# Kernel optimization log

Hardware: AMD Instinct MI355X
Metric: run time of the kernel (lower is better)

## Reference

```python
"""One inference step (DEPTH interleaved layers) of a hybrid decoder trunk, for a prompt group and a sample group sharing weights.

Layer i uses token mixer (i mod 2): even layers = sliding-window GQA with learned per-head sinks and rotary positions (window 128, banded blocks); odd layers = RetNet multi-scale retention (chunkwise recurrent form). Each mixer branch is widened Mamba-style: its single combined input projection also yields a SiLU gate of the branch width that multiplies the branch output before the output projection. Sandwich RMSNorm around every sub-layer; after the sub-layer a per-layer input embedding p[i] is projected to D_MODEL, gated by sigmoid(residual @ W_gate), and added.

Inputs:
  x_prompt (BATCH, SEQ, D_MODEL), x_sample (DEC_BATCH, DEC_SEQ, D_MODEL)
  cache_k_win, cache_v_win (N_ATTN_LAYERS, DEC_BATCH, WINDOW, ATTN_KV_HEADS, ATTN_HEAD_DIM): rotated keys / values of the last WINDOW past positions
  state_ret (N_RET_LAYERS, DEC_BATCH, RET_HEADS, RET_QK_DIM, RET_V_DIM): retention recurrent state
  p_prompt (DEPTH, BATCH, SEQ, PLE_DIM), p_sample (DEPTH, DEC_BATCH, DEC_SEQ, PLE_DIM)
  weights (see setup_inputs)
Outputs (tuple):
  y_prompt (BATCH, SEQ, D_MODEL)
  y_sample (DEC_BATCH, DEC_SEQ, D_MODEL)
  k_win_prompt, v_win_prompt (N_ATTN_LAYERS, BATCH, WINDOW, ATTN_KV_HEADS, ATTN_HEAD_DIM)
  k_win_sample, v_win_sample (N_ATTN_LAYERS, DEC_BATCH, WINDOW, ATTN_KV_HEADS, ATTN_HEAD_DIM)
  ret_state_prompt (N_RET_LAYERS, BATCH, RET_HEADS, RET_QK_DIM, RET_V_DIM)
  ret_state_sample (N_RET_LAYERS, DEC_BATCH, RET_HEADS, RET_QK_DIM, RET_V_DIM)
"""
import jax, jax.numpy as jnp
from jax import lax

D_MODEL = 1024
BATCH = 4
SEQ = 4096
DEPTH = 2
DEC_BATCH = 128
DEC_SEQ = 8
PAST_LEN = 16384

N_MIXERS = 2
N_ATTN_LAYERS = (DEPTH + 1) // 2
N_RET_LAYERS = DEPTH // 2
PLE_DIM = 256
ROPE_THETA = 10000.0
NORM_EPS = 1e-6
NEG_INF = -1e30
WINDOW = 128
ATTN_HEADS = 16
ATTN_KV_HEADS = 4
ATTN_HEAD_DIM = 64
ATTN_GROUP = ATTN_HEADS // ATTN_KV_HEADS
ATTN_Q_DIM = ATTN_HEADS * ATTN_HEAD_DIM
ATTN_KV_DIM = ATTN_KV_HEADS * ATTN_HEAD_DIM
ATTN_IN_DIM = 2 * ATTN_Q_DIM + 2 * ATTN_KV_DIM
RET_HEADS = 4
RET_QK_DIM = D_MODEL // RET_HEADS
RET_V_DIM = 2 * RET_QK_DIM
RET_VW = RET_HEADS * RET_V_DIM
RET_IN_DIM = 2 * D_MODEL + 2 * RET_VW
RET_CHUNK = 128


def rms_norm(x, g):
    xf = x.astype(jnp.float32)
    y = xf * lax.rsqrt(jnp.mean(xf * xf, axis=-1, keepdims=True) + NORM_EPS)
    return (y * g.astype(jnp.float32)).astype(x.dtype)


def rope(x, pos):
    half = x.shape[-1] // 2
    inv = ROPE_THETA ** (-jnp.arange(half, dtype=jnp.float32) / half)
    ang = pos.astype(jnp.float32)[:, None] * inv[None, :]
    cos = jnp.cos(ang)[None, :, None, :]
    sin = jnp.sin(ang)[None, :, None, :]
    xf = x.astype(jnp.float32)
    x1, x2 = xf[..., :half], xf[..., half:]
    return jnp.concatenate([x1 * cos - x2 * sin, x2 * cos + x1 * sin], axis=-1).astype(x.dtype)


def sink_softmax(s, sink, mask):
    s = jnp.where(mask, s, NEG_INF)
    m = jnp.maximum(jnp.max(s, axis=-1, keepdims=True), sink)
    p = jnp.exp(s - m)
    return p / (jnp.sum(p, axis=-1, keepdims=True) + jnp.exp(sink - m))


def swa_project(h, w_in, pos):
    B, T, _ = h.shape
    z = h @ w_in
    q, k, v, g = jnp.split(z, [ATTN_Q_DIM, ATTN_Q_DIM + ATTN_KV_DIM, ATTN_Q_DIM + 2 * ATTN_KV_DIM], axis=-1)
    q = rope(q.reshape(B, T, ATTN_HEADS, ATTN_HEAD_DIM), pos)
    k = rope(k.reshape(B, T, ATTN_KV_HEADS, ATTN_HEAD_DIM), pos)
    v = v.reshape(B, T, ATTN_KV_HEADS, ATTN_HEAD_DIM)
    return q, k, v, g


def swa_prompt(h, w_in, sinks, w_out):
    B, T, _ = h.shape
    nb = T // WINDOW
    q, k, v, g = swa_project(h, w_in, jnp.arange(T))
    qb = q.reshape(B, nb, WINDOW, ATTN_KV_HEADS, ATTN_GROUP, ATTN_HEAD_DIM)
    kb = k.reshape(B, nb, WINDOW, ATTN_KV_HEADS, ATTN_HEAD_DIM)
    vb = v.reshape(B, nb, WINDOW, ATTN_KV_HEADS, ATTN_HEAD_DIM)
    kp = jnp.concatenate([jnp.zeros_like(kb[:, :1]), kb], axis=1)
    vp = jnp.concatenate([jnp.zeros_like(vb[:, :1]), vb], axis=1)
    k_band = jnp.concatenate([kp[:, :-1], kp[:, 1:]], axis=2)
    v_band = jnp.concatenate([vp[:, :-1], vp[:, 1:]], axis=2)
    s = jnp.einsum('bnqkgd,bnskd->bnkgqs', qb, k_band, preferred_element_type=jnp.float32) * (ATTN_HEAD_DIM ** -0.5)
    qi = jnp.arange(WINDOW)[:, None] + WINDOW
    kj = jnp.arange(2 * WINDOW)[None, :]
    diff = qi - kj
    band = (diff >= 0) & (diff < WINDOW)
    not_before_start = (jnp.arange(nb)[:, None, None] > 0) | (kj[None] >= WINDOW)
    mask = (band[None] & not_before_start)[None, :, None, None]
    sink = sinks.astype(jnp.float32).reshape(ATTN_KV_HEADS, ATTN_GROUP, 1, 1)
    p = sink_softmax(s, sink, mask).astype(v.dtype)
    o = jnp.einsum('bnkgqs,bnskd->bnqkgd', p, v_band).reshape(B, T, ATTN_Q_DIM)
    y = (o * jax.nn.silu(g)) @ w_out
    return y, k[:, T - WINDOW:], v[:, T - WINDOW:]


def swa_sample(h, k_buf, v_buf, w_in, sinks, w_out):
    B, L, _ = h.shape
    pos = PAST_LEN + jnp.arange(L)
    q, k, v, g = swa_project(h, w_in, pos)
    kc = jnp.concatenate([k_buf, k], axis=1)
    vc = jnp.concatenate([v_buf, v], axis=1)
    kpos = jnp.concatenate([PAST_LEN - WINDOW + jnp.arange(WINDOW), pos])
    diff = pos[:, None] - kpos[None, :]
    mask = ((diff >= 0) & (diff < WINDOW))[None, None, None]
    qg = q.reshape(B, L, ATTN_KV_HEADS, ATTN_GROUP, ATTN_HEAD_DIM)
    s = jnp.einsum('bqkgd,bskd->bkgqs', qg, kc, preferred_element_type=jnp.float32) * (ATTN_HEAD_DIM ** -0.5)
    sink = sinks.astype(jnp.float32).reshape(ATTN_KV_HEADS, ATTN_GROUP, 1, 1)
    p = sink_softmax(s, sink, mask).astype(vc.dtype)
    o = jnp.einsum('bkgqs,bskd->bqkgd', p, vc).reshape(B, L, ATTN_Q_DIM)
    y = (o * jax.nn.silu(g)) @ w_out
    return y, kc[:, -WINDOW:], vc[:, -WINDOW:]


def ret_log_gamma():
    return jnp.log1p(-(2.0 ** (-5.0 - jnp.arange(RET_HEADS, dtype=jnp.float32))))


def ret_project(h, w_in, pos):
    B, T, _ = h.shape
    z = h @ w_in
    q, k, v, g = jnp.split(z, [D_MODEL, 2 * D_MODEL, 2 * D_MODEL + RET_VW], axis=-1)
    q = rope(q.reshape(B, T, RET_HEADS, RET_QK_DIM), pos)
    k = rope(k.reshape(B, T, RET_HEADS, RET_QK_DIM), pos) * (RET_QK_DIM ** -0.5)
    v = v.reshape(B, T, RET_HEADS, RET_V_DIM)
    return q, k, v, g


def retention_chunk(state, q, k, v, lg):
    L = q.shape[1]
    q = q.astype(jnp.float32)
    k = k.astype(jnp.float32)
    v = v.astype(jnp.float32)
    idx = jnp.arange(L, dtype=jnp.float32)
    diff = idx[:, None] - idx[None, :]
    dmask = jnp.where(diff[None] >= 0, jnp.exp(jnp.maximum(diff, 0.0)[None] * lg[:, None, None]), 0.0)
    a = jnp.einsum('bqhd,bshd->bhqs', q, k) * dmask[None]
    inner = jnp.einsum('bhqs,bshe->bqhe', a, v)
    cross = jnp.einsum('bqhd,bhde->bqhe', q, state) * jnp.exp((idx + 1.0)[:, None] * lg[None])[None, :, :, None]
    k_dec = k * jnp.exp((L - 1.0 - idx)[:, None] * lg[None])[None, :, :, None]
    new_state = jnp.exp(L * lg)[None, :, None, None] * state + jnp.einsum('bshd,bshe->bhde', k_dec, v)
    return new_state, inner + cross


def ret_output(o, g, w_out, dtype):
    B, T = o.shape[0], o.shape[1]
    mu = jnp.mean(o, axis=-1, keepdims=True)
    var = jnp.mean(jnp.square(o - mu), axis=-1, keepdims=True)
    on = ((o - mu) * lax.rsqrt(var + NORM_EPS)).reshape(B, T, RET_VW).astype(dtype)
    return (on * jax.nn.silu(g)) @ w_out


def ret_prompt(h, w_in, w_out):
    B, T, _ = h.shape
    nc = T // RET_CHUNK
    q, k, v, g = ret_project(h, w_in, jnp.arange(T))
    lg = ret_log_gamma()
    to_chunks = lambda a: jnp.moveaxis(a.reshape(B, nc, RET_CHUNK, a.shape[2], a.shape[3]), 1, 0)

    def step(state, qkv):
        qc, kc, vc = qkv
        return retention_chunk(state, qc, kc, vc, lg)

    state0 = jnp.zeros((B, RET_HEADS, RET_QK_DIM, RET_V_DIM), jnp.float32)
    state, o = lax.scan(step, state0, (to_chunks(q), to_chunks(k), to_chunks(v)))
    o = jnp.moveaxis(o, 0, 1).reshape(B, T, RET_HEADS, RET_V_DIM)
    return ret_output(o, g, w_out, h.dtype), state


def ret_sample(h, state, w_in, w_out):
    L = h.shape[1]
    q, k, v, g = ret_project(h, w_in, PAST_LEN + jnp.arange(L))
    new_state, o = retention_chunk(state.astype(jnp.float32), q, k, v, ret_log_gamma())
    return ret_output(o, g, w_out, h.dtype), new_state.astype(state.dtype)


def residual_update(x, y, p, g_post, w_ple, w_gate):
    x = x + rms_norm(y, g_post)
    return x + jax.nn.sigmoid(x @ w_gate) * (p @ w_ple)


def setup_inputs(seed: int = 0) -> dict:
    key = jax.random.key(seed)
    ks = jax.random.split(key, 18)
    f32 = jnp.float32
    nrm = lambda k, shape, scale: jax.random.normal(k, shape, f32) * scale
    return {
        'x_prompt': nrm(ks[0], (BATCH, SEQ, D_MODEL), 1.0),
        'x_sample': nrm(ks[1], (DEC_BATCH, DEC_SEQ, D_MODEL), 1.0),
        'cache_k_win': nrm(ks[2], (N_ATTN_LAYERS, DEC_BATCH, WINDOW, ATTN_KV_HEADS, ATTN_HEAD_DIM), 1.0),
        'cache_v_win': nrm(ks[3], (N_ATTN_LAYERS, DEC_BATCH, WINDOW, ATTN_KV_HEADS, ATTN_HEAD_DIM), 1.0),
        'state_ret': nrm(ks[4], (N_RET_LAYERS, DEC_BATCH, RET_HEADS, RET_QK_DIM, RET_V_DIM), 0.1),
        'p_prompt': nrm(ks[5], (DEPTH, BATCH, SEQ, PLE_DIM), 1.0),
        'p_sample': nrm(ks[6], (DEPTH, DEC_BATCH, DEC_SEQ, PLE_DIM), 1.0),
        'pre_norm': 1.0 + nrm(ks[7], (DEPTH, D_MODEL), 0.1),
        'post_norm': 1.0 + nrm(ks[8], (DEPTH, D_MODEL), 0.1),
        'w_in_attn': nrm(ks[9], (N_ATTN_LAYERS, D_MODEL, ATTN_IN_DIM), D_MODEL ** -0.5),
        'attn_sinks': nrm(ks[10], (N_ATTN_LAYERS, ATTN_HEADS), 0.5),
        'w_out_attn': nrm(ks[11], (N_ATTN_LAYERS, ATTN_Q_DIM, D_MODEL), ATTN_Q_DIM ** -0.5),
        'w_in_ret': nrm(ks[12], (N_RET_LAYERS, D_MODEL, RET_IN_DIM), D_MODEL ** -0.5),
        'w_out_ret': nrm(ks[13], (N_RET_LAYERS, RET_VW, D_MODEL), RET_VW ** -0.5),
        'w_ple': nrm(ks[14], (DEPTH, PLE_DIM, D_MODEL), PLE_DIM ** -0.5),
        'w_ple_gate': nrm(ks[15], (DEPTH, D_MODEL, D_MODEL), D_MODEL ** -0.5),
    }


def reference(x_prompt, x_sample, cache_k_win, cache_v_win, state_ret, p_prompt, p_sample,
              pre_norm, post_norm, w_in_attn, attn_sinks, w_out_attn, w_in_ret, w_out_ret,
              w_ple, w_ple_gate):
    xp, xs = x_prompt, x_sample
    kwp, vwp, kws, vws, srp, srs = [], [], [], [], [], []
    for i in range(DEPTH):
        j = i // N_MIXERS
        hp = rms_norm(xp, pre_norm[i])
        hs = rms_norm(xs, pre_norm[i])
        if i % N_MIXERS == 0:
            yp, kp, vp = swa_prompt(hp, w_in_attn[j], attn_sinks[j], w_out_attn[j])
            ys, kn, vn = swa_sample(hs, cache_k_win[j], cache_v_win[j], w_in_attn[j], attn_sinks[j], w_out_attn[j])
            kwp.append(kp); vwp.append(vp); kws.append(kn); vws.append(vn)
        else:
            yp, sp = ret_prompt(hp, w_in_ret[j], w_out_ret[j])
            ys, sn = ret_sample(hs, state_ret[j], w_in_ret[j], w_out_ret[j])
            srp.append(sp.astype(state_ret.dtype)); srs.append(sn)
        xp = residual_update(xp, yp, p_prompt[i], post_norm[i], w_ple[i], w_ple_gate[i])
        xs = residual_update(xs, ys, p_sample[i], post_norm[i], w_ple[i], w_ple_gate[i])
    k_win_prompt = jnp.stack(kwp)
    v_win_prompt = jnp.stack(vwp)
    k_win_sample = jnp.stack(kws)
    v_win_sample = jnp.stack(vws)
    ret_state_prompt = jnp.stack(srp)
    ret_state_sample = jnp.stack(srs)
    return (xp, xs, k_win_prompt, v_win_prompt, k_win_sample, v_win_sample, ret_state_prompt, ret_state_sample)
```

## Files before the change

kernel.hip:

```cpp
#include <hip/hip_runtime.h>
#include <hip/hip_cooperative_groups.h>
#include <cstdio>
#include <cstdint>
namespace cg = cooperative_groups;

#define LAS __attribute__((address_space(3)))
typedef unsigned short bf16_t;
typedef short bf16x8 __attribute__((ext_vector_type(8)));
typedef float f32x4 __attribute__((ext_vector_type(4)));
typedef float f32x2 __attribute__((ext_vector_type(2)));
typedef unsigned u32x2 __attribute__((ext_vector_type(2)));
typedef unsigned u32x4 __attribute__((ext_vector_type(4)));

constexpr int MP = 16384, MS = 1024, MT = MP + MS;
constexpr int NT = 512;
#define REP_P0 1
#define REP_GIN 1
#define REP_ATT 1
#define REP_RA 1
#define REP_RS 1
#define REP_RSMP 1
#define REP_SYNC 0
#define REP_ROW 1
#define REP_GN1 1
constexpr int LDS_BYTES = 140 * 1024;
constexpr float EPS = 1e-6f;

constexpr size_t OFF_YP = 0, OFF_YS = 16777216, OFF_KWP = 17825792, OFF_VWP = 17956864, OFF_KWS = 18087936, OFF_VWS = 22282240, OFF_RSP = 26476544, OFF_RSS = 28573696;

constexpr size_t al256(size_t x) { return (x + 255) & ~(size_t)255; }
constexpr size_t WS_WT_IN_ATTN = 0;
constexpr size_t WS_WT_OUT_ATTN = WS_WT_IN_ATTN + (size_t)2560 * 1024 * 2;
constexpr size_t WS_WT_IN_RET = WS_WT_OUT_ATTN + (size_t)1024 * 1024 * 2;
constexpr size_t WS_WT_OUT_RET = WS_WT_IN_RET + (size_t)6144 * 1024 * 2;
constexpr size_t WS_WT_GATE = WS_WT_OUT_RET + (size_t)1024 * 2048 * 2;
constexpr size_t WS_WT_PLE = WS_WT_GATE + (size_t)2 * 1024 * 1024 * 2;
constexpr size_t WS_TABA = WS_WT_PLE + (size_t)2 * 1024 * 256 * 2;
constexpr size_t WS_TABR = WS_TABA + (size_t)4104 * 32 * 8;
constexpr size_t WS_H = al256(WS_TABR + (size_t)4104 * 128 * 8);
constexpr size_t WS_PB = WS_H + (size_t)MT * 1024 * 2;
constexpr size_t WS_PLE = WS_PB + (size_t)2 * MT * 256 * 2;
constexpr size_t WS_Y = WS_PLE + (size_t)MT * 1024 * 4;
constexpr size_t WS_X1 = WS_Y + (size_t)MT * 1024 * 4;
constexpr size_t WS_X2 = WS_X1 + (size_t)MT * 1024 * 4;
constexpr size_t WS_OG = WS_X2 + (size_t)MT * 1024 * 4;
constexpr size_t WS_ZQ = WS_OG + (size_t)MT * 2048 * 2;
constexpr size_t WS_ZK = WS_ZQ + (size_t)MT * 1024 * 2;
constexpr size_t WS_ZG = WS_ZK + (size_t)MT * 1024 * 2;
constexpr size_t WS_VTP = WS_ZG + (size_t)MT * 2048 * 2;
constexpr size_t WS_VTS = WS_VTP + (size_t)16 * 512 * 4096 * 2;
constexpr size_t WS_ABUF = WS_VTS + (size_t)128 * 4 * 512 * 8 * 2;
constexpr size_t WS_KDT = WS_ABUF + (size_t)512 * 128 * 128 * 2;
constexpr size_t WS_ORET = WS_KDT + (size_t)512 * 256 * 128 * 2;
constexpr size_t WS_BAR = WS_ORET + (size_t)MT * 2048 * 4;
constexpr size_t WS_END = WS_BAR + 16384;

struct Params {
    const float *x_prompt, *x_sample, *cache_k, *cache_v, *state_ret, *p_prompt, *p_sample, *pre_norm, *post_norm, *w_in_attn, *sinks, *w_out_attn, *w_in_ret, *w_out_ret, *w_ple, *w_gate;
    float* out; unsigned char* ws;
};

__device__ __forceinline__ unsigned cvt_pk_bf16(float lo, float hi) { unsigned r; asm volatile("v_cvt_pk_bf16_f32 %0, %1, %2" : "=v"(r) : "v"(lo), "v"(hi)); return r; }
__device__ __forceinline__ u32x2 pk4(f32x4 v) { u32x2 w; w.x = cvt_pk_bf16(v[0], v[1]); w.y = cvt_pk_bf16(v[2], v[3]); return w; }
__device__ __forceinline__ float bf2f(bf16_t b) { return __uint_as_float(((unsigned)b) << 16); }
__device__ __forceinline__ float bflo(unsigned w) { return __uint_as_float(w << 16); }
__device__ __forceinline__ float bfhi(unsigned w) { return __uint_as_float(w & 0xffff0000u); }
__device__ __forceinline__ float silu_f(float x) { return x / (1.f + __expf(-x)); }
__device__ __forceinline__ float sigmoid_f(float x) { return 1.f / (1.f + __expf(-x)); }
__device__ __forceinline__ float wave_sum(float v) {
#pragma unroll
    for (int o = 32; o >= 1; o >>= 1) v += __shfl_xor(v, o, 64);
    return v;
}
__device__ __forceinline__ int otid() { int t = threadIdx.x; asm volatile("" : "+v"(t)); return t; }
__device__ __forceinline__ float ret_lg(int h) { return log1pf(-exp2f(-5.f - (float)h)); }

#define XB_TMO      128
#define XB_XCNT(j)  (256  + 64 * (j))
#define XB_XSUB(j)  (1280 + 64 * (j))
#define XB_XGEN(j)  (2304 + 64 * (j))
#define XB_TOP      3328
#define XB_TOPGEN   3392
#define XCD_BAR_WORDS 3456
#define XB_SPIN_CAP (1u << 18)

__device__ __forceinline__ unsigned xb_ld(unsigned* p)              { return __hip_atomic_load(p, __ATOMIC_RELAXED, __HIP_MEMORY_SCOPE_AGENT); }
__device__ __forceinline__ unsigned xb_add(unsigned* p, unsigned v) { return __hip_atomic_fetch_add(p, v, __ATOMIC_RELAXED, __HIP_MEMORY_SCOPE_AGENT); }
__device__ __forceinline__ unsigned xb_xcc_id() { return (unsigned)__builtin_amdgcn_s_getreg((3 << 11) | 20) & 0xFu; }
#define XB_SPIN(cond, bar) do { unsigned _sp = 0; while (cond) { __builtin_amdgcn_s_sleep(1); \
    if ((++_sp & 255u) == 0u) { if (xb_ld(&(bar)[XB_TMO])) break; if (_sp > XB_SPIN_CAP) { atomicAdd(&(bar)[XB_TMO], 1u); break; } } } } while (0)

struct XcdBarrier {
    unsigned* bar; unsigned x;
    volatile LAS unsigned* st;
};

__device__ __forceinline__ XcdBarrier xcd_barrier_post(unsigned* bar, volatile LAS unsigned* st) {
    XcdBarrier b; b.bar = bar; b.x = xb_xcc_id(); b.st = st;
    if (threadIdx.x == 0) (void)xb_add(&bar[XB_XCNT(b.x)], 1u);
    return b;
}
__device__ __forceinline__ void xcd_barrier_complete(unsigned* bar, unsigned x, unsigned& nloc, unsigned& nx) {
    const unsigned G = gridDim.x * gridDim.y * gridDim.z;
    unsigned sum, cnt, mine, sp = 0u;
    for (;;) {
        sum = 0u; cnt = 0u; mine = 0u;
#pragma unroll
        for (unsigned j = 0; j < 16; ++j) { const unsigned c = xb_ld(&bar[XB_XCNT(j)]); sum += c; cnt += (c > 0u) ? 1u : 0u; mine = (j == x) ? c : mine; }
        if (sum == G) break;
        __builtin_amdgcn_s_sleep(1);
        if ((++sp & 255u) == 0u) { if (xb_ld(&bar[XB_TMO])) break; if (sp > XB_SPIN_CAP) { atomicAdd(&bar[XB_TMO], 1u); break; } }
    }
    nloc = mine > 0u ? mine : 1u; nx = cnt > 0u ? cnt : 1u;
}

__device__ __forceinline__ void xcd_barrier(const XcdBarrier& b) {
    asm volatile("s_waitcnt vmcnt(0)" ::: "memory");
    __syncthreads();
    if (threadIdx.x == 0) {
        unsigned* bar = b.bar;
        __builtin_amdgcn_s_waitcnt(0);
        unsigned nloc = b.st[0], nx = b.st[1];
        if (nloc == 0u) { xcd_barrier_complete(bar, b.x, nloc, nx); b.st[0] = nloc; b.st[1] = nx; }
        const unsigned old = xb_add(&bar[XB_XSUB(b.x)], 1u);
        const unsigned gen = old / nloc;
        if (old + 1u == (gen + 1u) * nloc) {
            __builtin_amdgcn_fence(__ATOMIC_RELEASE, "agent");
            asm volatile("s_waitcnt vmcnt(0)" ::: "memory");
            const unsigned og = xb_add(&bar[XB_TOP], 1u);
            const unsigned tg = og / nx;
            if (og + 1u == (tg + 1u) * nx) xb_add(&bar[XB_TOPGEN], 1u);
            else XB_SPIN(xb_ld(&bar[XB_TOPGEN]) == tg, bar);
            __builtin_amdgcn_fence(__ATOMIC_ACQUIRE, "agent");
            xb_add(&bar[XB_XGEN(b.x)], 1u);
            asm volatile("s_waitcnt vmcnt(0)" ::: "memory");
        } else {
            XB_SPIN(xb_ld(&bar[XB_XGEN(b.x)]) == gen, bar);
            __builtin_amdgcn_fence(__ATOMIC_ACQUIRE, "agent");
            asm volatile("s_waitcnt vmcnt(0)" ::: "memory");
        }
    }
    __syncthreads();
}

namespace pg8 {
constexpr int BM = 256, BK = 64, HALF = 128, HTB = HALF * BK * 2, STAGE_BYTES = 8 * HTB, NXCD = 8, WGM = 8;
__host__ __device__ __forceinline__ int lds_byte(int r, int c) { const int st = (r >> 4) * 2 + (c >> 5), rr = r & 15, cc = c & 31, ob = rr * 64 + cc * 2; return st * 1024 + (ob ^ (((ob >> 9) & 1) << 5)); }
__host__ __device__ __forceinline__ void stage_rc(int b, int& R, int& C) { const int st = b / 1024, sb = b % 1024, swz = sb ^ (((sb >> 9) & 1) << 5); R = (st >> 1) * 16 + swz / 64; C = (st & 1) * 32 + (swz % 64) / 2; }
struct Unit { int pm, pn; };
struct Gemm { const bf16_t* A; const bf16_t* Bt; int M, N, K; };
struct StaticOrder {
    int nM, nN, nwg, G, c;
    __host__ __device__ void init(int M, int N, int G_, int c_) { nM = M / BM; nN = N / BM; nwg = nM * nN; G = G_; c = c_; }
    __host__ __device__ bool next(int i, Unit& u) const {
        const long L = (long)i * G + c; if (L >= nwg) return false;
        int wgid = (int)L; { const int q = nwg / NXCD, r = nwg % NXCD, xcd = wgid % NXCD, off = wgid / NXCD; wgid = (xcd < r ? xcd * (q + 1) : r * (q + 1) + (xcd - r) * q) + off; }
        const int nig = WGM * nN, gid = wgid / nig, fm = gid * WGM, gsz = (nM - fm) < WGM ? (nM - fm) : WGM;
        u.pm = fm + ((wgid % nig) % gsz); u.pn = (wgid % nig) / gsz; return true;
    }
};

template <class Epi>
__device__ __forceinline__ void gemm_phase(LAS unsigned char* lds, const Gemm g, const StaticOrder& S, const Epi& E) {
    const int tid = otid(), wid = __builtin_amdgcn_readfirstlane(tid >> 6), lane = tid & 63, wr = wid >> 2, wc = wid & 3, fr = lane & 15, fq = lane >> 4;
    const int K = g.K, nt = K / BK;
    unsigned voffA[2], voffB[2];
#pragma unroll
    for (int i = 0; i < 2; ++i) { int R, C; stage_rc(tid * 16 + i * 8192, R, C); voffA[i] = (unsigned)(R * K + C) * 2u; voffB[i] = voffA[i]; }
    const size_t kstep = (size_t)(BK * 2);
    const size_t hstep = (size_t)HALF * K * 2;
    const size_t tstep = 2 * hstep;
    const unsigned ldsw = (unsigned)wid * 1024u;
    const int aoff = lds_byte(wr * 64 + fr, fq * 8), boff = lds_byte(wc * 32 + fr, fq * 8);
#define PG8_SA(b, h) (((b) * 2 + (h)) * HTB)
#define PG8_SB(b, h) ((4 + (b) * 2 + (h)) * HTB)
#define PG8_STAGE(bufoff, gbase, voff) do { _Pragma("unroll") for (int _i = 0; _i < 2; ++_i) \
        __builtin_amdgcn_global_load_lds((const unsigned*)((const char*)(gbase) + (voff)[_i]), (LAS unsigned*)(lds + (bufoff) + ldsw + _i * 8192), 16, 0, 0); } while (0)
#define PG8_LDA(dst, b, h) do { _Pragma("unroll") for (int m = 0; m < 4; ++m) _Pragma("unroll") for (int k = 0; k < 2; ++k) dst[m][k] = *(const LAS bf16x8*)(lds + PG8_SA(b, h) + aoff + m * 2048 + k * 1024); } while (0)
#define PG8_LDB(dst, b, h) do { _Pragma("unroll") for (int n = 0; n < 2; ++n) _Pragma("unroll") for (int k = 0; k < 2; ++k) dst[n][k] = *(const LAS bf16x8*)(lds + PG8_SB(b, h) + boff + n * 2048 + k * 1024); } while (0)
#define PG8_MMA(ai, bj, At, Bt) do { __builtin_amdgcn_s_setprio(1); _Pragma("unroll") for (int m = 0; m < 4; ++m) _Pragma("unroll") for (int n = 0; n < 2; ++n) _Pragma("unroll") for (int k = 0; k < 2; ++k) \
        acc[ai][bj][m][n] = __builtin_amdgcn_mfma_f32_16x16x32_bf16(Bt[n][k], At[m][k], acc[ai][bj][m][n], 0, 0, 0); __builtin_amdgcn_s_setprio(0); } while (0)
#define PG8_WAIT_V(n) asm volatile("s_waitcnt vmcnt(" #n ")" ::: "memory")
#define PG8_WAIT_L(n) asm volatile("s_waitcnt lgkmcnt(" #n ")" ::: "memory")
#define PG8_BAR __builtin_amdgcn_s_barrier()
#define PG8_SCHED __builtin_amdgcn_sched_barrier(0)
#define PG8_PTRS(u, pa, pb) do { const char* _a = (const char*)g.A + (size_t)(u).pm * tstep; const char* _b = (const char*)g.Bt + (size_t)(u).pn * tstep; if (Epi::swap(u)) { pa = _b; pb = _a; } else { pa = _a; pb = _b; } } while (0)
    Unit cur, nxt; int ui = 0;
    if (!S.next(0, cur)) return;
    f32x4 acc[2][2][4][2];
#pragma unroll
    for (int a = 0; a < 2; ++a)
#pragma unroll
        for (int b = 0; b < 2; ++b)
#pragma unroll
            for (int m = 0; m < 4; ++m)
#pragma unroll
                for (int n = 0; n < 2; ++n) acc[a][b][m][n] = (f32x4){0.f, 0.f, 0.f, 0.f};
    bf16x8 At[4][2], B0[2][2], B1[2][2];
    const char* cA; const char* cB;
    PG8_PTRS(cur, cA, cB);
    PG8_STAGE(PG8_SB(0, 0), cB, voffB); PG8_STAGE(PG8_SA(0, 0), cA, voffA); PG8_STAGE(PG8_SB(0, 1), cB + hstep, voffB); PG8_STAGE(PG8_SA(0, 1), cA + hstep, voffA);
    if (wr == 1) PG8_BAR;
    PG8_WAIT_V(4); PG8_BAR;
    PG8_STAGE(PG8_SB(1, 0), cB + kstep, voffB); PG8_STAGE(PG8_SA(1, 0), cA + kstep, voffA); PG8_STAGE(PG8_SB(1, 1), cB + hstep + kstep, voffB);
    PG8_WAIT_V(6); PG8_BAR;
    for (;;) {
        const bool has_next = S.next(ui + 1, nxt);
        const char* nA = cA; const char* nB = cB;
        if (has_next) PG8_PTRS(nxt, nA, nB);
        for (int t = 0; t < nt; t += 2) {
            const bool last = (t == nt - 2);
            const char* a1 = cA + (size_t)(t + 1) * kstep;
            const char* a2 = last ? nA : cA + (size_t)(t + 2) * kstep; const char* b2 = last ? nB : cB + (size_t)(t + 2) * kstep;
            const char* a3 = a2 + kstep; const char* b3 = b2 + kstep;
            PG8_LDB(B0, 0, 0); PG8_SCHED; PG8_LDA(At, 0, 0); PG8_STAGE(PG8_SA(1, 1), a1 + hstep, voffA);
            PG8_WAIT_L(8); PG8_BAR; PG8_WAIT_L(0); PG8_MMA(0, 0, At, B0); PG8_BAR; PG8_SCHED;
            PG8_LDB(B1, 0, 1); PG8_STAGE(PG8_SB(0, 0), b2, voffB);
            PG8_BAR; PG8_WAIT_L(0); PG8_MMA(0, 1, At, B1); PG8_BAR;
            PG8_LDA(At, 0, 1); PG8_STAGE(PG8_SA(0, 0), a2, voffA);
            PG8_BAR; PG8_WAIT_L(0); PG8_MMA(1, 0, At, B0); PG8_BAR; PG8_SCHED;
            PG8_STAGE(PG8_SB(0, 1), b2 + hstep, voffB);
            PG8_WAIT_V(6); PG8_BAR; PG8_MMA(1, 1, At, B1); PG8_BAR;
            PG8_LDB(B0, 1, 0); PG8_SCHED; PG8_LDA(At, 1, 0); PG8_STAGE(PG8_SA(0, 1), a2 + hstep, voffA);
            PG8_WAIT_L(8); PG8_BAR; PG8_WAIT_L(0); PG8_MMA(0, 0, At, B0); PG8_BAR; PG8_SCHED;
            PG8_LDB(B1, 1, 1); PG8_STAGE(PG8_SB(1, 0), b3, voffB);
            PG8_BAR; PG8_WAIT_L(0); PG8_MMA(0, 1, At, B1); PG8_BAR;
            PG8_LDA(At, 1, 1); PG8_STAGE(PG8_SA(1, 0), a3, voffA);
            PG8_BAR; PG8_WAIT_L(0); PG8_MMA(1, 0, At, B0); PG8_BAR; PG8_SCHED;
            PG8_STAGE(PG8_SB(1, 1), b3 + hstep, voffB);
            PG8_WAIT_V(6); PG8_BAR; PG8_MMA(1, 1, At, B1); PG8_BAR;
        }
        E(acc, cur, wr, wc, fr, fq);
        if (!has_next) break;
#pragma unroll
        for (int a = 0; a < 2; ++a)
#pragma unroll
            for (int b = 0; b < 2; ++b)
#pragma unroll
                for (int m = 0; m < 4; ++m)
#pragma unroll
                    for (int n = 0; n < 2; ++n) acc[a][b][m][n] = (f32x4){0.f, 0.f, 0.f, 0.f};
        cur = nxt; cA = nA; cB = nB; ++ui;
    }
    PG8_WAIT_V(0);
    if (wr == 0) PG8_BAR;
    PG8_BAR;
#undef PG8_SA
#undef PG8_SB
#undef PG8_STAGE
#undef PG8_LDA
#undef PG8_LDB
#undef PG8_MMA
#undef PG8_WAIT_V
#undef PG8_WAIT_L
#undef PG8_BAR
#undef PG8_SCHED
#undef PG8_PTRS
}
}
using pg8::Unit;

struct EpiF32 {
    float* C; int ldc;
    __device__ __forceinline__ static bool swap(const Unit&) { return false; }
    __device__ __forceinline__ void operator()(const f32x4 (&acc)[2][2][4][2], const Unit& u, int wr, int wc, int fr, int fq) const {
        const int row0 = u.pm * 256 + wr * 64 + fr, col0 = u.pn * 256 + wc * 32 + 4 * fq;
#pragma unroll
        for (int ai = 0; ai < 2; ++ai)
#pragma unroll
            for (int m = 0; m < 4; ++m) { float* rowp = C + (size_t)(row0 + ai * 128 + m * 16) * ldc + col0;
#pragma unroll
                for (int bj = 0; bj < 2; ++bj)
#pragma unroll
                    for (int n = 0; n < 2; ++n) *(f32x4*)(rowp + bj * 128 + n * 16) = acc[ai][bj][m][n]; }
    }
};
struct EpiGate {
    const float* X1; const float* PLE; float* O;
    __device__ __forceinline__ static bool swap(const Unit&) { return false; }
    __device__ __forceinline__ void operator()(const f32x4 (&acc)[2][2][4][2], const Unit& u, int wr, int wc, int fr, int fq) const {
        const int row0 = u.pm * 256 + wr * 64 + fr, col0 = u.pn * 256 + wc * 32 + 4 * fq;
#pragma unroll
        for (int ai = 0; ai < 2; ++ai)
#pragma unroll
            for (int m = 0; m < 4; ++m) { const size_t ro = (size_t)(row0 + ai * 128 + m * 16) * 1024 + col0;
#pragma unroll
                for (int bj = 0; bj < 2; ++bj)
#pragma unroll
                    for (int n = 0; n < 2; ++n) { const size_t o = ro + bj * 128 + n * 16; const f32x4 x1 = *(const f32x4*)(X1 + o), pl = *(const f32x4*)(PLE + o), a = acc[ai][bj][m][n]; f32x4 r;
#pragma unroll
                        for (int j = 0; j < 4; ++j) r[j] = x1[j] + sigmoid_f(a[j]) * pl[j];
                        *(f32x4*)(O + o) = r; } }
    }
};
struct EpiInAttn {
    bf16_t *Zq, *Zk, *Zg, *vTp, *vTs; const float* tab; float* out;
    __device__ __forceinline__ static bool swap(const Unit& u) { return u.pn == 5; }
    __device__ __forceinline__ void operator()(const f32x4 (&acc)[2][2][4][2], const Unit& u, int wr, int wc, int fr, int fq) const {
        const int pn = u.pn;
        if (pn < 5) {
            const bool isq = pn < 4;
            const int fi = 16 * (wc & 1) + 4 * fq;
#pragma unroll
            for (int ai = 0; ai < 2; ++ai)
#pragma unroll
                for (int m = 0; m < 4; ++m) {
                    const int r = u.pm * 256 + ai * 128 + wr * 64 + m * 16 + fr;
                    const int pi = r < MP ? (r & 4095) : 4096 + ((r - MP) & 7);
                    const f32x4 t0 = *(const f32x4*)(tab + ((size_t)pi * 32 + fi) * 2), t1 = *(const f32x4*)(tab + ((size_t)pi * 32 + fi) * 2 + 4);
                    const float cs[4] = {t0[0], t0[2], t1[0], t1[2]}, sn[4] = {t0[1], t0[3], t1[1], t1[3]};
#pragma unroll
                    for (int bj = 0; bj < 2; ++bj) {
                        const f32x4 x1 = acc[ai][bj][m][0], x2 = acc[ai][bj][m][1]; f32x4 o1, o2;
#pragma unroll
                        for (int j = 0; j < 4; ++j) { o1[j] = x1[j] * cs[j] - x2[j] * sn[j]; o2[j] = x2[j] * cs[j] + x1[j] * sn[j]; }
                        const int hh = 2 * bj + (wc >> 1), d1 = 16 * (wc & 1) + 4 * fq;
                        if (isq) {
                            bf16_t* p = Zq + (size_t)r * 1024 + pn * 256 + hh * 64 + d1;
                            *(u32x2*)p = pk4(o1 * 0.125f); *(u32x2*)(p + 32) = pk4(o2 * 0.125f);
                        } else {
                            bf16_t* p = Zk + (size_t)r * 256 + hh * 64 + d1;
                            *(u32x2*)p = pk4(o1); *(u32x2*)(p + 32) = pk4(o2);
                            if (r < MP) { const int t = r & 4095; if (t >= 3968) { float* dst = out + OFF_KWP + ((size_t)((r >> 12) * 128 + t - 3968) * 4 + hh) * 64 + d1; *(f32x4*)dst = o1; *(f32x4*)(dst + 32) = o2; } }
                            else { const int rs = r - MP; float* dst = out + OFF_KWS + ((size_t)((rs >> 3) * 128 + 120 + (rs & 7)) * 4 + hh) * 64 + d1; *(f32x4*)dst = o1; *(f32x4*)(dst + 32) = o2; }
                        }
                    }
                    asm volatile("" ::: "memory");
                }
        } else if (pn == 5) {
#pragma unroll
            for (int ai = 0; ai < 2; ++ai)
#pragma unroll
                for (int m = 0; m < 4; ++m) {
                    const int e = ai * 128 + wr * 64 + m * 16 + fr, kvh = e >> 6, d = e & 63;
#pragma unroll
                    for (int bj = 0; bj < 2; ++bj)
#pragma unroll
                        for (int n = 0; n < 2; ++n) {
                            const int tok = u.pm * 256 + bj * 128 + wc * 32 + n * 16 + 4 * fq; const f32x4 v = acc[ai][bj][m][n];
                            if (tok < MP) { const int b = tok >> 12, t = tok & 4095;
                                *(u32x2*)(vTp + ((size_t)((b * 4 + kvh) * 64 + d)) * 4096 + t) = pk4(v);
                                if (t >= 3968) {
#pragma unroll
                                    for (int jj = 0; jj < 4; ++jj) out[OFF_VWP + ((size_t)(b * 128 + t - 3968 + jj) * 4 + kvh) * 64 + d] = v[jj]; }
                            } else { const int ts = tok - MP, bs = ts >> 3, l0 = ts & 7;
                                *(u32x2*)(vTs + ((size_t)((bs * 4 + kvh) * 64 + d)) * 8 + l0) = pk4(v);
#pragma unroll
                                for (int jj = 0; jj < 4; ++jj) out[OFF_VWS + ((size_t)(bs * 128 + 120 + l0 + jj) * 4 + kvh) * 64 + d] = v[jj]; }
                        }
                }
        } else {
#pragma unroll
            for (int ai = 0; ai < 2; ++ai)
#pragma unroll
                for (int m = 0; m < 4; ++m) { const int r = u.pm * 256 + ai * 128 + wr * 64 + m * 16 + fr;
#pragma unroll
                    for (int bj = 0; bj < 2; ++bj)
#pragma unroll
                        for (int n = 0; n < 2; ++n) { const f32x4 a = acc[ai][bj][m][n]; f32x4 s;
#pragma unroll
                            for (int j = 0; j < 4; ++j) s[j] = silu_f(a[j]);
                            *(u32x2*)(Zg + (size_t)r * 1024 + (pn - 6) * 256 + bj * 128 + wc * 32 + n * 16 + 4 * fq) = pk4(s); } }
        }
    }
};
struct EpiInRet {
    bf16_t *Zq, *Zk, *Zg, *vTp, *vTs; const float* tab;
    __device__ __forceinline__ static bool swap(const Unit& u) { return u.pn >= 8 && u.pn < 16; }
    __device__ __forceinline__ void operator()(const f32x4 (&acc)[2][2][4][2], const Unit& u, int wr, int wc, int fr, int fq) const {
        const int pn = u.pn;
        if (pn < 8) {
            const bool isq = pn < 4; const float sc = isq ? 1.f : 0.0625f;
            bf16_t* Z = isq ? Zq : Zk; const int hc = (pn & 3) * 256;
#pragma unroll
            for (int ai = 0; ai < 2; ++ai)
#pragma unroll
                for (int m = 0; m < 4; ++m) {
                    const int r = u.pm * 256 + ai * 128 + wr * 64 + m * 16 + fr;
                    const int pi = r < MP ? (r & 4095) : 4096 + ((r - MP) & 7);
#pragma unroll
                    for (int n = 0; n < 2; ++n) {
                        const int d = wc * 32 + n * 16 + 4 * fq;
                        const f32x4 t0 = *(const f32x4*)(tab + ((size_t)pi * 128 + d) * 2), t1 = *(const f32x4*)(tab + ((size_t)pi * 128 + d) * 2 + 4);
                        const float cs[4] = {t0[0], t0[2], t1[0], t1[2]}, sn[4] = {t0[1], t0[3], t1[1], t1[3]};
                        const f32x4 x1 = acc[ai][0][m][n], x2 = acc[ai][1][m][n]; f32x4 o1, o2;
#pragma unroll
                        for (int j = 0; j < 4; ++j) { o1[j] = (x1[j] * cs[j] - x2[j] * sn[j]) * sc; o2[j] = (x2[j] * cs[j] + x1[j] * sn[j]) * sc; }
                        bf16_t* p = Z + (size_t)r * 1024 + hc + d;
                        *(u32x2*)p = pk4(o1); *(u32x2*)(p + 128) = pk4(o2);
                    }
                }
        } else if (pn < 16) {
#pragma unroll
            for (int ai = 0; ai < 2; ++ai)
#pragma unroll
                for (int m = 0; m < 4; ++m) {
                    const int eg = (pn - 8) * 256 + ai * 128 + wr * 64 + m * 16 + fr, h = eg >> 9, e = eg & 511;
#pragma unroll
                    for (int bj = 0; bj < 2; ++bj)
#pragma unroll
                        for (int n = 0; n < 2; ++n) {
                            const int tok = u.pm * 256 + bj * 128 + wc * 32 + n * 16 + 4 * fq; const u32x2 w = pk4(acc[ai][bj][m][n]);
                            if (tok < MP) { const int b = tok >> 12, t = tok & 4095; *(u32x2*)(vTp + ((size_t)((b * 4 + h) * 512 + e)) * 4096 + t) = w; }
                            else { const int ts = tok - MP, bs = ts >> 3, l0 = ts & 7; *(u32x2*)(vTs + ((size_t)((bs * 4 + h) * 512 + e)) * 8 + l0) = w; }
                        }
                }
        } else {
#pragma unroll
            for (int ai = 0; ai < 2; ++ai)
#pragma unroll
                for (int m = 0; m < 4; ++m) { const int r = u.pm * 256 + ai * 128 + wr * 64 + m * 16 + fr;
#pragma unroll
                    for (int bj = 0; bj < 2; ++bj)
#pragma unroll
                        for (int n = 0; n < 2; ++n) { const f32x4 a = acc[ai][bj][m][n]; f32x4 s;
#pragma unroll
                            for (int j = 0; j < 4; ++j) s[j] = silu_f(a[j]);
                            *(u32x2*)(Zg + (size_t)r * 2048 + (pn - 16) * 256 + bj * 128 + wc * 32 + n * 16 + 4 * fq) = pk4(s); } }
        }
    }
};

__device__ __forceinline__ void transpose_tile(const float* __restrict__ W, bf16_t* __restrict__ Wt, int K, int N, bool perm, int tile, LAS float* T) {
    const int tid = otid(), ntn = N >> 6;
    const int n0 = (tile % ntn) * 64, k0 = (tile / ntn) * 64, nn = tid & 63;
    const int nd = n0 + nn; int ns = nd;
    if (perm && nd < 1280) { const int p = nd & 63; ns = (nd - p) + (p >> 5) * 16 + (p & 15) + ((p >> 4) & 1) * 32; }
#pragma unroll
    for (int i = 0; i < 8; ++i) { const int kk = (tid >> 6) + 8 * i; T[kk * 65 + nn] = W[(size_t)(k0 + kk) * N + ns]; }
    __syncthreads();
    const int kk2 = (tid & 31) * 2;
#pragma unroll
    for (int i = 0; i < 4; ++i) { const int n2 = (tid >> 5) + 16 * i; *(unsigned*)(Wt + (size_t)(n0 + n2) * K + k0 + kk2) = cvt_pk_bf16(T[kk2 * 65 + n2], T[(kk2 + 1) * 65 + n2]); }
    __syncthreads();
}

__device__ __forceinline__ void rms_rows(const float* __restrict__ Xa, const float* __restrict__ Xb, const float* __restrict__ g, bf16_t* __restrict__ H, int G) {
    const int tid_o = otid(), wave = tid_o >> 6, lane = tid_o & 63;
    for (int row = blockIdx.x * 8 + wave; row < MT; row += G * 8) {
        const float* x = row < MP ? Xa + (size_t)row * 1024 : Xb + (size_t)(row - MP) * 1024;
        f32x4 v[4]; float ss = 0.f;
#pragma unroll
        for (int i = 0; i < 4; ++i) { v[i] = *(const f32x4*)(x + lane * 4 + 256 * i); ss += v[i][0] * v[i][0] + v[i][1] * v[i][1] + v[i][2] * v[i][2] + v[i][3] * v[i][3]; }
        ss = wave_sum(ss);
        const float rr = rsqrtf(ss * (1.f / 1024.f) + EPS);
#pragma unroll
        for (int i = 0; i < 4; ++i) { const f32x4 gg = *(const f32x4*)(g + lane * 4 + 256 * i); *(u32x2*)(H + (size_t)row * 1024 + lane * 4 + 256 * i) = pk4(v[i] * rr * gg); }
    }
}
__device__ __forceinline__ void resid_rows(const float* __restrict__ Xa, const float* __restrict__ Xb, const float* __restrict__ Y, const float* __restrict__ g, float* __restrict__ X1, bf16_t* __restrict__ H, int G) {
    const int tid_o = otid(), wave = tid_o >> 6, lane = tid_o & 63;
    for (int row = blockIdx.x * 8 + wave; row < MT; row += G * 8) {
        const float* x = row < MP ? Xa + (size_t)row * 1024 : Xb + (size_t)(row - MP) * 1024;
        const float* y = Y + (size_t)row * 1024;
        f32x4 v[4]; float ss = 0.f;
#pragma unroll
        for (int i = 0; i < 4; ++i) { v[i] = *(const f32x4*)(y + lane * 4 + 256 * i); ss += v[i][0] * v[i][0] + v[i][1] * v[i][1] + v[i][2] * v[i][2] + v[i][3] * v[i][3]; }
        ss = wave_sum(ss);
        const float rr = rsqrtf(ss * (1.f / 1024.f) + EPS);
#pragma unroll
        for (int i = 0; i < 4; ++i) { const int c = lane * 4 + 256 * i; const f32x4 gg = *(const f32x4*)(g + c), xx = *(const f32x4*)(x + c); const f32x4 o = xx + v[i] * rr * gg;
            *(f32x4*)(X1 + (size_t)row * 1024 + c) = o; *(u32x2*)(H + (size_t)row * 1024 + c) = pk4(o); }
    }
}


struct SkF32 { float* C; __device__ __forceinline__ void operator()(int row, int col, f32x4 v) const { *(f32x4*)(C + (size_t)row * 1024 + col) = v; } };
struct SkGate { const float* X1; const float* PLE; float* O;
    __device__ __forceinline__ void operator()(int row, int col, f32x4 a) const { const size_t o = (size_t)row * 1024 + col; const f32x4 x1 = *(const f32x4*)(X1 + o), pl = *(const f32x4*)(PLE + o); f32x4 r;
#pragma unroll
        for (int j = 0; j < 4; ++j) r[j] = x1[j] + sigmoid_f(a[j]) * pl[j];
        *(f32x4*)(O + o) = r; } };
template <class Epi>
__device__ __forceinline__ void skinny_gemm(LAS unsigned char* lds, const bf16_t* __restrict__ A, const bf16_t* __restrict__ Bt, int K, const Epi& E, int G) {
    LAS float* red = (LAS float*)lds;
    const int tid = otid(), w = tid >> 6, lane = tid & 63, l16 = lane & 15, g = lane >> 4;
    const int KS = K >> 3, nks = KS >> 5;
    for (int u = blockIdx.x; u < 256; u += G) {
        const int row0 = (u >> 4) * 64, col0 = (u & 15) * 64;
        const bf16_t* ap = A + (size_t)(row0 + l16) * K + w * KS + 8 * g;
        const bf16_t* bp = Bt + (size_t)(col0 + l16) * K + w * KS + 8 * g;
        f32x4 acc[4][4];
#pragma unroll
        for (int mt = 0; mt < 4; ++mt)
#pragma unroll
            for (int nt = 0; nt < 4; ++nt) acc[mt][nt] = (f32x4){0.f, 0.f, 0.f, 0.f};
#pragma unroll 4
        for (int ks = 0; ks < nks; ++ks) {
            bf16x8 af[4], bf[4];
#pragma unroll
            for (int t = 0; t < 4; ++t) { af[t] = *(const bf16x8*)(ap + (size_t)(16 * t) * K + 32 * ks); bf[t] = *(const bf16x8*)(bp + (size_t)(16 * t) * K + 32 * ks); }
#pragma unroll
            for (int mt = 0; mt < 4; ++mt)
#pragma unroll
                for (int nt = 0; nt < 4; ++nt) acc[mt][nt] = __builtin_amdgcn_mfma_f32_16x16x32_bf16(bf[nt], af[mt], acc[mt][nt], 0, 0, 0);
        }
        __syncthreads();
#pragma unroll
        for (int mt = 0; mt < 4; ++mt)
#pragma unroll
            for (int nt = 0; nt < 4; ++nt) *(LAS f32x4*)(red + (w * 64 + 16 * mt + l16) * 68 + 16 * nt + 4 * g) = acc[mt][nt];
        __syncthreads();
#pragma unroll
        for (int j = 0; j < 2; ++j) { const int q = tid + 512 * j, row = q >> 4, c4 = (q & 15) * 4; f32x4 sum = *(const LAS f32x4*)(red + row * 68 + c4);
#pragma unroll
            for (int ww = 1; ww < 8; ++ww) sum += *(const LAS f32x4*)(red + (ww * 64 + row) * 68 + c4);
            E(row0 + row, col0 + c4, sum); }
    }
}

__device__ __forceinline__ void attn_prompt(LAS unsigned char* lds, const bf16_t* __restrict__ Zq, const bf16_t* __restrict__ Zk, const bf16_t* __restrict__ Zg, const bf16_t* __restrict__ vTp,
                                            const float* __restrict__ sinks, bf16_t* __restrict__ OG, int G) {
    LAS bf16_t* Ks = (LAS bf16_t*)lds;
    LAS bf16_t* Vt = (LAS bf16_t*)(lds + 256 * 72 * 2);
    const int tid = otid(), w = tid >> 6, lane = tid & 63, l16 = lane & 15, g = lane >> 4;
    for (int it = blockIdx.x; it < 512; it += G) {
        const int kvh = it & 3, nb = (it >> 2) & 31, b = it >> 7;
        __syncthreads();
#pragma unroll
        for (int i = 0; i < 4; ++i) { const int ch = tid + 512 * i, s = ch >> 3, c8 = ch & 7, t = (nb - 1) * 128 + s;
            u32x4 val = {0u, 0u, 0u, 0u}; if (t >= 0) val = *(const u32x4*)(Zk + (size_t)(b * 4096 + t) * 256 + kvh * 64 + c8 * 8);
            *(LAS u32x4*)(Ks + s * 72 + c8 * 8) = val; }
#pragma unroll
        for (int i = 0; i < 4; ++i) { const int ch = tid + 512 * i, d = ch >> 5, s0 = (ch & 31) * 8, t0 = (nb - 1) * 128 + s0;
            u32x4 val = {0u, 0u, 0u, 0u}; if (t0 >= 0) val = *(const u32x4*)(vTp + ((size_t)((b * 4 + kvh) * 64 + d)) * 4096 + t0);
            *(LAS u32x4*)(Vt + d * 264 + s0) = val; }
        __syncthreads();
        const int head = kvh * 4 + (w >> 1);
        const float sk = sinks[head];
        for (int qi = 0; qi < 4; ++qi) {
            const int qt = (w & 1) * 4 + qi;
            const size_t tq = (size_t)b * 4096 + nb * 128 + qt * 16 + l16;
            bf16x8 qf[2];
#pragma unroll
            for (int ks = 0; ks < 2; ++ks) qf[ks] = *(const bf16x8*)(Zq + tq * 1024 + head * 64 + ks * 32 + g * 8);
            f32x4 sa[9];
#pragma unroll
            for (int j = 0; j < 9; ++j) { sa[j] = (f32x4){0.f, 0.f, 0.f, 0.f};
#pragma unroll
                for (int ks = 0; ks < 2; ++ks) { const bf16x8 kf = *(const LAS bf16x8*)(Ks + (16 * (qt + j) + l16) * 72 + ks * 32 + g * 8);
                    sa[j] = __builtin_amdgcn_mfma_f32_16x16x32_bf16(kf, qf[ks], sa[j], 0, 0, 0); } }
            float mx = sk;
#pragma unroll
            for (int j = 0; j < 9; ++j)
#pragma unroll
                for (int r = 0; r < 4; ++r) {
                    bool vis = true;
                    if (j == 0) vis = (4 * g + r) > l16;
                    if (j == 8) vis = (4 * g + r) <= l16;
                    if (nb == 0 && (qt + j) < 8) vis = false;
                    sa[j][r] = vis ? sa[j][r] : -1e30f;
                    mx = fmaxf(mx, sa[j][r]);
                }
            mx = fmaxf(mx, __shfl_xor(mx, 16, 64)); mx = fmaxf(mx, __shfl_xor(mx, 32, 64));
            float sum = 0.f;
#pragma unroll
            for (int j = 0; j < 9; ++j)
#pragma unroll
                for (int r = 0; r < 4; ++r) { const float p = __expf(sa[j][r] - mx); sa[j][r] = p; sum += p; }
            sum += __shfl_xor(sum, 16, 64); sum += __shfl_xor(sum, 32, 64);
            const float inv = 1.f / (sum + __expf(sk - mx));
            f32x4 oa[4];
#pragma unroll
            for (int dt = 0; dt < 4; ++dt) oa[dt] = (f32x4){0.f, 0.f, 0.f, 0.f};
#pragma unroll
            for (int u = 0; u < 5; ++u) {
                u32x4 pw; pw.x = cvt_pk_bf16(sa[2 * u][0], sa[2 * u][1]); pw.y = cvt_pk_bf16(sa[2 * u][2], sa[2 * u][3]);
                if (u < 4) { pw.z = cvt_pk_bf16(sa[2 * u + 1][0], sa[2 * u + 1][1]); pw.w = cvt_pk_bf16(sa[2 * u + 1][2], sa[2 * u + 1][3]); } else { pw.z = 0u; pw.w = 0u; }
                const bf16x8 pf = __builtin_bit_cast(bf16x8, pw);
                const int k0 = 16 * (qt + 2 * u) + 4 * g, k1 = (u < 4) ? k0 + 16 : k0;
#pragma unroll
                for (int dt = 0; dt < 4; ++dt) {
                    const u32x2 v0 = *(const LAS u32x2*)(Vt + (16 * dt + l16) * 264 + k0), v1 = *(const LAS u32x2*)(Vt + (16 * dt + l16) * 264 + k1);
                    u32x4 vw; vw.x = v0.x; vw.y = v0.y; vw.z = v1.x; vw.w = v1.y;
                    oa[dt] = __builtin_amdgcn_mfma_f32_16x16x32_bf16(__builtin_bit_cast(bf16x8, vw), pf, oa[dt], 0, 0, 0);
                }
            }
#pragma unroll
            for (int dt = 0; dt < 4; ++dt) {
                const size_t o = tq * 1024 + head * 64 + 16 * dt + 4 * g;
                const u32x2 gw = *(const u32x2*)(Zg + o);
                f32x4 r; r[0] = oa[dt][0] * inv * bflo(gw.x); r[1] = oa[dt][1] * inv * bfhi(gw.x); r[2] = oa[dt][2] * inv * bflo(gw.y); r[3] = oa[dt][3] * inv * bfhi(gw.y);
                *(u32x2*)(OG + o) = pk4(r);
            }
        }
    }
}

__device__ __forceinline__ void attn_sample(LAS unsigned char* lds, const Params& P, const bf16_t* __restrict__ Zq, const bf16_t* __restrict__ Zk, const bf16_t* __restrict__ Zg, const bf16_t* __restrict__ vTs,
                                            bf16_t* __restrict__ OG, int G) {
    LAS float* Kc = (LAS float*)lds;
    LAS float* Vc = Kc + 136 * 68;
    LAS float* Qs = Vc + 136 * 68;
    LAS float* Sc = Qs + 32 * 68;
    const int tid = otid();
    for (int it = blockIdx.x; it < 512; it += G) {
        const int bs = it >> 2, kvh = it & 3;
        __syncthreads();
#pragma unroll
        for (int i = 0; i < 4; ++i) { const int ch = tid + 512 * i, j = ch >> 4, d4 = (ch & 15) * 4;
            const size_t src = ((size_t)(bs * 128 + j) * 4 + kvh) * 64 + d4;
            const f32x4 kv = *(const f32x4*)(P.cache_k + src), vv = *(const f32x4*)(P.cache_v + src);
            *(LAS f32x4*)(Kc + j * 68 + d4) = kv; *(LAS f32x4*)(Vc + j * 68 + d4) = vv;
            if (j >= 8) { const size_t dst = ((size_t)(bs * 128 + j - 8) * 4 + kvh) * 64 + d4; *(f32x4*)(P.out + OFF_KWS + dst) = kv; *(f32x4*)(P.out + OFF_VWS + dst) = vv; } }
        { const int l = tid >> 6, d = tid & 63;
          Kc[(128 + l) * 68 + d] = bf2f(Zk[(size_t)(MP + bs * 8 + l) * 256 + kvh * 64 + d]);
          Vc[(128 + l) * 68 + d] = bf2f(vTs[((size_t)((bs * 4 + kvh) * 64 + d)) * 8 + l]); }
#pragma unroll
        for (int i = 0; i < 4; ++i) { const int e = tid + 512 * i, rr = e >> 6, d = e & 63, hq = rr >> 3, l = rr & 7;
            Qs[rr * 68 + d] = bf2f(Zq[(size_t)(MP + bs * 8 + l) * 1024 + (kvh * 4 + hq) * 64 + d]); }
        __syncthreads();
        const int rr = tid >> 4, kl = tid & 15, l = rr & 7, hq = rr >> 3, head = kvh * 4 + hq;
        const float sk = P.sinks[head];
        float mx = sk;
#pragma unroll 1
        for (int m = 0; m < 9; ++m) {
            const int key = kl + 16 * m;
            if (key < 136) {
                float dot = -1e30f;
                const bool vis = key < 128 ? (key > l) : ((key - 128) <= l);
                if (vis) { float a = 0.f;
#pragma unroll
                    for (int d4 = 0; d4 < 16; ++d4) { const f32x4 q = *(const LAS f32x4*)(Qs + rr * 68 + d4 * 4), k = *(const LAS f32x4*)(Kc + key * 68 + d4 * 4); a += q[0] * k[0] + q[1] * k[1] + q[2] * k[2] + q[3] * k[3]; }
                    dot = a; }
                Sc[rr * 140 + key] = dot; mx = fmaxf(mx, dot);
            }
        }
#pragma unroll
        for (int o = 1; o < 16; o <<= 1) mx = fmaxf(mx, __shfl_xor(mx, o, 64));
        float sum = 0.f;
#pragma unroll 1
        for (int m = 0; m < 9; ++m) { const int key = kl + 16 * m;
            if (key < 136) { const float sv = Sc[rr * 140 + key]; const float p = sv > -1e29f ? __expf(sv - mx) : 0.f; sum += p; Sc[rr * 140 + key] = p; } }
#pragma unroll
        for (int o = 1; o < 16; o <<= 1) sum += __shfl_xor(sum, o, 64);
        const float inv = 1.f / (sum + __expf(sk - mx));
        __syncthreads();
        f32x4 o = {0.f, 0.f, 0.f, 0.f};
        for (int key = 0; key < 136; ++key) { const float p = Sc[rr * 140 + key]; const f32x4 v = *(const LAS f32x4*)(Vc + key * 68 + kl * 4); o += v * p; }
        const size_t oo = (size_t)(MP + bs * 8 + l) * 1024 + head * 64 + kl * 4;
        const u32x2 gw = *(const u32x2*)(Zg + oo);
        f32x4 r; r[0] = o[0] * inv * bflo(gw.x); r[1] = o[1] * inv * bfhi(gw.x); r[2] = o[2] * inv * bflo(gw.y); r[3] = o[3] * inv * bfhi(gw.y);
        *(u32x2*)(OG + oo) = pk4(r);
    }
}

__device__ __forceinline__ void ret_A(LAS unsigned char* lds, const bf16_t* __restrict__ Zq, const bf16_t* __restrict__ Zk, bf16_t* __restrict__ ABUF, bf16_t* __restrict__ KDT, int G) {
    LAS bf16_t* Qs = (LAS bf16_t*)lds;
    LAS bf16_t* Ks = (LAS bf16_t*)(lds + 128 * 264 * 2);
    const int tid = otid(), w = tid >> 6, lane = tid & 63, l16 = lane & 15, g = lane >> 4;
    for (int it = blockIdx.x; it < 512; it += G) {
        const int c = it & 31, h = (it >> 5) & 3, b = it >> 7;
        const float lg = ret_lg(h);
        const size_t tok0 = (size_t)b * 4096 + c * 128;
        __syncthreads();
#pragma unroll
        for (int i = 0; i < 8; ++i) { const int ch = tid + 512 * i, s = ch >> 5, c8 = (ch & 31) * 8; const size_t src = (tok0 + s) * 1024 + h * 256 + c8;
            *(LAS u32x4*)(Qs + s * 264 + c8) = *(const u32x4*)(Zq + src); *(LAS u32x4*)(Ks + s * 264 + c8) = *(const u32x4*)(Zk + src); }
        __syncthreads();
        const int i_row = 16 * w + l16;
#pragma unroll
        for (int nt = 0; nt < 8; ++nt) {
            f32x4 a = {0.f, 0.f, 0.f, 0.f};
            if (nt <= w) {
#pragma unroll
                for (int ks = 0; ks < 8; ++ks) { const bf16x8 kf = *(const LAS bf16x8*)(Ks + (16 * nt + l16) * 264 + ks * 32 + g * 8), qf = *(const LAS bf16x8*)(Qs + i_row * 264 + ks * 32 + g * 8);
                    a = __builtin_amdgcn_mfma_f32_16x16x32_bf16(kf, qf, a, 0, 0, 0); }
#pragma unroll
                for (int r = 0; r < 4; ++r) { const int s = 16 * nt + 4 * g + r; a[r] = (s <= i_row) ? a[r] * __expf((float)(i_row - s) * lg) : 0.f; }
            }
            *(u32x2*)(ABUF + ((size_t)it * 128 + i_row) * 128 + 16 * nt + 4 * g) = pk4(a);
        }
        { const int d = tid & 255, sg0 = tid >> 8;
#pragma unroll
          for (int k = 0; k < 8; ++k) { const int s0 = 8 * (sg0 + 2 * k); float v[8];
#pragma unroll
              for (int jj = 0; jj < 8; ++jj) v[jj] = bf2f(Ks[(s0 + jj) * 264 + d]) * __expf((float)(127 - s0 - jj) * lg);
              u32x4 wv; wv.x = cvt_pk_bf16(v[0], v[1]); wv.y = cvt_pk_bf16(v[2], v[3]); wv.z = cvt_pk_bf16(v[4], v[5]); wv.w = cvt_pk_bf16(v[6], v[7]);
              *(u32x4*)(KDT + ((size_t)it * 256 + d) * 128 + s0) = wv; } }
    }
}

__device__ __forceinline__ void ret_seq_unit(LAS unsigned char* lds, int u, const bf16_t* __restrict__ Zq, const bf16_t* __restrict__ vTp, const bf16_t* __restrict__ ABUF, const bf16_t* __restrict__ KDT,
                                             float* __restrict__ ORET, float* __restrict__ out) {
    LAS bf16_t* ST = (LAS bf16_t*)lds;
    LAS bf16_t* VT = (LAS bf16_t*)(lds + 2 * 64 * 264 * 2);
    const int tid = otid(), w = tid >> 6, lane = tid & 63, l16 = lane & 15, g = lane >> 4;
    const int xcd = u & 7, jj = u >> 3, bh = xcd * 2 + (jj >> 3), es = jj & 7, b = bh >> 2, h = bh & 3;
    const float lg = ret_lg(h), g128 = __expf(128.f * lg), gi = __expf((float)(16 * w + l16 + 1) * lg);
    __syncthreads();
    for (int e = tid; e < 64 * 264 / 2; e += NT) ((LAS unsigned*)ST)[e] = 0u;
    const bf16_t* vrow = vTp + ((size_t)bh * 512 + es * 64 + (tid >> 3)) * 4096 + (tid & 7) * 16;
    LAS bf16_t* vdst = VT + (tid >> 3) * 136 + (tid & 7) * 16;
    { const u32x4 a = *(const u32x4*)vrow, bq = *(const u32x4*)(vrow + 8); *(LAS u32x4*)vdst = a; *(LAS u32x4*)(vdst + 8) = bq; }
    f32x4 sacc[2][4];
#pragma unroll
    for (int dt = 0; dt < 2; ++dt)
#pragma unroll
        for (int et = 0; et < 4; ++et) sacc[dt][et] = (f32x4){0.f, 0.f, 0.f, 0.f};
    const bf16_t* aptr = ABUF + ((size_t)bh * 32 * 128 + 16 * w + l16) * 128 + 8 * g;
    const bf16_t* qptr = Zq + ((size_t)b * 4096 + 16 * w + l16) * 1024 + h * 256 + 8 * g;
    const bf16_t* kptr = KDT + ((size_t)bh * 32 * 256 + 32 * w + l16) * 128 + 8 * g;
    float* optr = ORET + ((size_t)b * 4096 + 16 * w + l16) * 2048 + h * 512 + es * 64 + 4 * g;
    bf16x8 af[4], qf[8], kf[2][4];
#pragma unroll
    for (int ks = 0; ks < 4; ++ks) af[ks] = *(const bf16x8*)(aptr + 32 * ks);
#pragma unroll
    for (int kd = 0; kd < 8; ++kd) qf[kd] = *(const bf16x8*)(qptr + 32 * kd);
    __syncthreads();
    for (int c = 0; c < 32; ++c) {
        const int buf = c & 1;
#pragma unroll
        for (int dt = 0; dt < 2; ++dt)
#pragma unroll
            for (int ks = 0; ks < 4; ++ks) kf[dt][ks] = *(const bf16x8*)(kptr + (size_t)c * 256 * 128 + dt * 2048 + 32 * ks);
        u32x4 nv0 = {0u, 0u, 0u, 0u}, nv1 = {0u, 0u, 0u, 0u};
        if (c < 31) { nv0 = *(const u32x4*)(vrow + (c + 1) * 128); nv1 = *(const u32x4*)(vrow + (c + 1) * 128 + 8); }
        const LAS bf16_t* VTb = VT + buf * 64 * 136; const LAS bf16_t* STb = ST + buf * 64 * 264;
#pragma unroll
        for (int et = 0; et < 4; ++et) {
            f32x4 oin = {0.f, 0.f, 0.f, 0.f}, ocr = {0.f, 0.f, 0.f, 0.f};
#pragma unroll
            for (int ks = 0; ks < 4; ++ks) { const bf16x8 vf = *(const LAS bf16x8*)(VTb + (16 * et + l16) * 136 + 32 * ks + 8 * g); oin = __builtin_amdgcn_mfma_f32_16x16x32_bf16(vf, af[ks], oin, 0, 0, 0); }
#pragma unroll
            for (int kd = 0; kd < 8; ++kd) { const bf16x8 sf = *(const LAS bf16x8*)(STb + (16 * et + l16) * 264 + 32 * kd + 8 * g); ocr = __builtin_amdgcn_mfma_f32_16x16x32_bf16(sf, qf[kd], ocr, 0, 0, 0); }
            *(f32x4*)(optr + (size_t)c * 128 * 2048 + 16 * et) = oin + ocr * gi;
        }
        if (c < 31) {
#pragma unroll
            for (int ks = 0; ks < 4; ++ks) af[ks] = *(const bf16x8*)(aptr + (size_t)(c + 1) * 128 * 128 + 32 * ks);
#pragma unroll
            for (int kd = 0; kd < 8; ++kd) qf[kd] = *(const bf16x8*)(qptr + (size_t)(c + 1) * 128 * 1024 + 32 * kd);
        }
#pragma unroll
        for (int dt = 0; dt < 2; ++dt)
#pragma unroll
            for (int et = 0; et < 4; ++et) sacc[dt][et] *= g128;
#pragma unroll
        for (int et = 0; et < 4; ++et)
#pragma unroll
            for (int ks = 0; ks < 4; ++ks) { const bf16x8 vf = *(const LAS bf16x8*)(VTb + (16 * et + l16) * 136 + 32 * ks + 8 * g);
#pragma unroll
                for (int dt = 0; dt < 2; ++dt) sacc[dt][et] = __builtin_amdgcn_mfma_f32_16x16x32_bf16(kf[dt][ks], vf, sacc[dt][et], 0, 0, 0); }
#pragma unroll
        for (int dt = 0; dt < 2; ++dt)
#pragma unroll
            for (int et = 0; et < 4; ++et) *(LAS u32x2*)(ST + ((buf ^ 1) * 64 + 16 * et + l16) * 264 + 32 * w + 16 * dt + 4 * g) = pk4(sacc[dt][et]);
        if (c < 31) { LAS bf16_t* d2 = vdst + (buf ^ 1) * 64 * 136; *(LAS u32x4*)d2 = nv0; *(LAS u32x4*)(d2 + 8) = nv1; }
        __syncthreads();
    }
#pragma unroll
    for (int dt = 0; dt < 2; ++dt)
#pragma unroll
        for (int et = 0; et < 4; ++et)
#pragma unroll
            for (int r = 0; r < 4; ++r) out[OFF_RSP + ((size_t)bh * 256 + 32 * w + 16 * dt + 4 * g + r) * 512 + es * 64 + 16 * et + l16] = sacc[dt][et][r];
}

__device__ __forceinline__ void ret_sample(LAS unsigned char* lds, const Params& P, const bf16_t* __restrict__ Zq, const bf16_t* __restrict__ Zk, const bf16_t* __restrict__ vTs, float* __restrict__ ORET, unsigned* ctr) {
    LAS float* qs = (LAS float*)lds;
    LAS float* kds = qs + 2048;
    LAS float* A8 = kds + 2048;
    LAS float* red = A8 + 64;
    volatile LAS int* slot = (volatile LAS int*)(lds + LDS_BYTES - 32);
    for (;;) {
        const int tid = otid();
        __syncthreads();
        if (tid == 0) *slot = (int)atomicAdd(ctr, 1u);
        __syncthreads();
        const int it = *slot;
        if (it >= 512) break;
        const int bs = it >> 2, h = it & 3;
        const float lg = ret_lg(h), g8 = __expf(8.f * lg), ig8 = __expf(-8.f * lg);
#pragma unroll
        for (int k = 0; k < 4; ++k) { const int e = tid + 512 * k, i = e >> 8, d = e & 255; const size_t src = (size_t)(MP + bs * 8 + i) * 1024 + h * 256 + d;
            qs[d * 8 + i] = bf2f(Zq[src]) * __expf((float)(i + 1) * lg); kds[d * 8 + i] = bf2f(Zk[src]) * __expf((float)(7 - i) * lg); }
        __syncthreads();
        if (tid < 64) { const int i = tid >> 3, s = tid & 7; float a = 0.f;
            if (s <= i) { for (int d = 0; d < 256; ++d) a += qs[d * 8 + i] * kds[d * 8 + s]; a *= ig8; }
            A8[tid] = a; }
        const int eg = tid & 127, dp = tid >> 7, e0 = 4 * eg;
        float vv[8][4];
#pragma unroll
        for (int jj = 0; jj < 4; ++jj) { const u32x4 wv = *(const u32x4*)(vTs + ((size_t)((bs * 4 + h) * 512 + e0 + jj)) * 8);
            vv[0][jj] = bflo(wv.x); vv[1][jj] = bfhi(wv.x); vv[2][jj] = bflo(wv.y); vv[3][jj] = bfhi(wv.y); vv[4][jj] = bflo(wv.z); vv[5][jj] = bfhi(wv.z); vv[6][jj] = bflo(wv.w); vv[7][jj] = bfhi(wv.w); }
        f32x4 cr[8];
#pragma unroll
        for (int i = 0; i < 8; ++i) cr[i] = (f32x4){0.f, 0.f, 0.f, 0.f};
        const size_t sbase = ((size_t)(bs * 4 + h) * 256) * 512 + e0;
#pragma unroll 8
        for (int dd = 0; dd < 64; ++dd) {
            const int d = dp * 64 + dd;
            const f32x4 st = *(const f32x4*)(P.state_ret + sbase + (size_t)d * 512);
            const f32x4 qa = *(const LAS f32x4*)(qs + d * 8), qb = *(const LAS f32x4*)(qs + d * 8 + 4), ka = *(const LAS f32x4*)(kds + d * 8), kb = *(const LAS f32x4*)(kds + d * 8 + 4);
            const float q8[8] = {qa[0], qa[1], qa[2], qa[3], qb[0], qb[1], qb[2], qb[3]}, k8[8] = {ka[0], ka[1], ka[2], ka[3], kb[0], kb[1], kb[2], kb[3]};
            f32x4 ns = st * g8;
#pragma unroll
            for (int s = 0; s < 8; ++s)
#pragma unroll
                for (int jj = 0; jj < 4; ++jj) ns[jj] += k8[s] * vv[s][jj];
            *(f32x4*)(P.out + OFF_RSS + sbase + (size_t)d * 512) = ns;
#pragma unroll
            for (int i = 0; i < 8; ++i) cr[i] += st * q8[i];
        }
#pragma unroll
        for (int i = 0; i < 8; ++i) *(LAS f32x4*)(red + (dp * 8 + i) * 512 + e0) = cr[i];
        __syncthreads();
        { const int i = tid >> 6, e8 = (tid & 63) * 8;
          float o[8];
#pragma unroll
          for (int jj = 0; jj < 8; ++jj) o[jj] = red[(0 * 8 + i) * 512 + e8 + jj] + red[(1 * 8 + i) * 512 + e8 + jj] + red[(2 * 8 + i) * 512 + e8 + jj] + red[(3 * 8 + i) * 512 + e8 + jj];
#pragma unroll
          for (int jj = 0; jj < 8; ++jj) { const u32x4 wv = *(const u32x4*)(vTs + ((size_t)((bs * 4 + h) * 512 + e8 + jj)) * 8);
              const float v8[8] = {bflo(wv.x), bfhi(wv.x), bflo(wv.y), bfhi(wv.y), bflo(wv.z), bfhi(wv.z), bflo(wv.w), bfhi(wv.w)};
#pragma unroll
              for (int s = 0; s < 8; ++s) o[jj] += A8[i * 8 + s] * v8[s]; }
          float* dst = ORET + (size_t)(MP + bs * 8 + i) * 2048 + h * 512 + e8;
          *(f32x4*)dst = (f32x4){o[0], o[1], o[2], o[3]}; *(f32x4*)(dst + 4) = (f32x4){o[4], o[5], o[6], o[7]}; }
    }
}

__device__ __forceinline__ void ret_gnorm(const float* __restrict__ ORET, const bf16_t* __restrict__ Zg, bf16_t* __restrict__ OG, int G) {
    const int tid_o = otid(), wave = tid_o >> 6, lane = tid_o & 63;
    for (int task = blockIdx.x * 8 + wave; task < MT * 4; task += G * 8) {
        const size_t o = (size_t)(task >> 2) * 2048 + (task & 3) * 512 + lane * 8;
        const f32x4 a = *(const f32x4*)(ORET + o), b = *(const f32x4*)(ORET + o + 4);
        const float mu = wave_sum(a[0] + a[1] + a[2] + a[3] + b[0] + b[1] + b[2] + b[3]) * (1.f / 512.f);
        const f32x4 da = a - mu, db = b - mu;
        const float var = wave_sum(da[0] * da[0] + da[1] * da[1] + da[2] * da[2] + da[3] * da[3] + db[0] * db[0] + db[1] * db[1] + db[2] * db[2] + db[3] * db[3]) * (1.f / 512.f);
        const float rs = rsqrtf(var + EPS);
        const u32x4 gw = *(const u32x4*)(Zg + o);
        u32x4 r;
        r.x = cvt_pk_bf16(da[0] * rs * bflo(gw.x), da[1] * rs * bfhi(gw.x)); r.y = cvt_pk_bf16(da[2] * rs * bflo(gw.y), da[3] * rs * bfhi(gw.y));
        r.z = cvt_pk_bf16(db[0] * rs * bflo(gw.z), db[1] * rs * bfhi(gw.z)); r.w = cvt_pk_bf16(db[2] * rs * bflo(gw.w), db[3] * rs * bfhi(gw.w));
        *(u32x4*)(OG + o) = r;
    }
}

__global__ void __launch_bounds__(NT) hybrid_fwd(Params P) {
    extern __shared__ __attribute__((aligned(16))) unsigned char lds_raw[];
    LAS unsigned char* lds = (LAS unsigned char*)lds_raw;
    cg::grid_group grid = cg::this_grid();
    const int G = gridDim.x, tid = threadIdx.x;
    unsigned char* ws = P.ws;
    bf16_t* WT_IN_ATTN = (bf16_t*)(ws + WS_WT_IN_ATTN); bf16_t* WT_OUT_ATTN = (bf16_t*)(ws + WS_WT_OUT_ATTN); bf16_t* WT_IN_RET = (bf16_t*)(ws + WS_WT_IN_RET); bf16_t* WT_OUT_RET = (bf16_t*)(ws + WS_WT_OUT_RET);
    bf16_t* WT_GATE = (bf16_t*)(ws + WS_WT_GATE); bf16_t* WT_PLE = (bf16_t*)(ws + WS_WT_PLE);
    float* TABA = (float*)(ws + WS_TABA); float* TABR = (float*)(ws + WS_TABR);
    bf16_t* H = (bf16_t*)(ws + WS_H); bf16_t* PB = (bf16_t*)(ws + WS_PB);
    float* PLE = (float*)(ws + WS_PLE); float* Y = (float*)(ws + WS_Y); float* X1 = (float*)(ws + WS_X1); float* X2 = (float*)(ws + WS_X2);
    bf16_t* OG = (bf16_t*)(ws + WS_OG); bf16_t* ZQ = (bf16_t*)(ws + WS_ZQ); bf16_t* ZK = (bf16_t*)(ws + WS_ZK); bf16_t* ZG = (bf16_t*)(ws + WS_ZG);
    bf16_t* VTP = (bf16_t*)(ws + WS_VTP); bf16_t* VTS = (bf16_t*)(ws + WS_VTS); bf16_t* ABUF = (bf16_t*)(ws + WS_ABUF); bf16_t* KDT = (bf16_t*)(ws + WS_KDT); float* ORET = (float*)(ws + WS_ORET);
    pg8::StaticOrder SO;
    volatile LAS unsigned* bst = (volatile LAS unsigned*)(lds + LDS_BYTES - 16);
    if (tid < 4) bst[tid] = 0u;
    __syncthreads();
    const XcdBarrier xbar = xcd_barrier_post((unsigned*)(ws + WS_BAR), bst);
#define GSYNC() xcd_barrier(xbar)

for (int rep_ = 0; rep_ < REP_P0; ++rep_) {
    for (int t = blockIdx.x; t < 3584; t += G) {
        LAS float* T = (LAS float*)lds;
        if (t < 640) transpose_tile(P.w_in_attn, WT_IN_ATTN, 1024, 2560, true, t, T);
        else if (t < 896) transpose_tile(P.w_out_attn, WT_OUT_ATTN, 1024, 1024, false, t - 640, T);
        else if (t < 2432) transpose_tile(P.w_in_ret, WT_IN_RET, 1024, 6144, false, t - 896, T);
        else if (t < 2944) transpose_tile(P.w_out_ret, WT_OUT_RET, 2048, 1024, false, t - 2432, T);
        else if (t < 3200) transpose_tile(P.w_gate, WT_GATE, 1024, 1024, false, t - 2944, T);
        else if (t < 3456) transpose_tile(P.w_gate + 1024 * 1024, WT_GATE + 1024 * 1024, 1024, 1024, false, t - 3200, T);
        else if (t < 3520) transpose_tile(P.w_ple, WT_PLE, 256, 1024, false, t - 3456, T);
        else transpose_tile(P.w_ple + 256 * 1024, WT_PLE + 1024 * 256, 256, 1024, false, t - 3520, T);
    }
    for (int e = blockIdx.x * NT + tid; e < 4104 * 160; e += G * NT) {
        const int pi = e / 160, f = e % 160; const int pos = pi < 4096 ? pi : 16384 + (pi - 4096);
        if (f < 32) { const float inv = powf(10000.f, -(float)f / 32.f), ang = (float)pos * inv; TABA[((size_t)pi * 32 + f) * 2] = cosf(ang); TABA[((size_t)pi * 32 + f) * 2 + 1] = sinf(ang); }
        else { const int f2 = f - 32; const float inv = powf(10000.f, -(float)f2 / 128.f), ang = (float)pos * inv; TABR[((size_t)pi * 128 + f2) * 2] = cosf(ang); TABR[((size_t)pi * 128 + f2) * 2 + 1] = sinf(ang); }
    }
    for (int e = blockIdx.x * NT + tid; e < 2 * MT * 64; e += G * NT) {
        const int i = e / (MT * 64), rem = e % (MT * 64), row = rem >> 6, c4 = (rem & 63) * 4;
        const float* src = row < MP ? P.p_prompt + ((size_t)i * MP + row) * 256 + c4 : P.p_sample + ((size_t)i * MS + row - MP) * 256 + c4;
        *(u32x2*)(PB + ((size_t)i * MT + row) * 256 + c4) = pk4(*(const f32x4*)src);
    }
    rms_rows(P.x_prompt, P.x_sample, P.pre_norm, H, G);
}
    grid.sync();

for (int rep_ = 0; rep_ < REP_GIN; ++rep_) {
    { pg8::Gemm g{H, WT_IN_ATTN, MT, 2560, 1024}; SO.init(MT, 2560, G, blockIdx.x);
      EpiInAttn E{ZQ, ZK, ZG, VTP, VTS, TABA, P.out}; pg8::gemm_phase(lds, g, SO, E); }
    { pg8::Gemm g{PB, WT_PLE, MP, 1024, 256}; SO.init(MP, 1024, G, blockIdx.x);
      EpiF32 E{PLE, 1024}; pg8::gemm_phase(lds, g, SO, E);
      skinny_gemm(lds, PB + (size_t)MP * 256, WT_PLE, 256, SkF32{PLE + (size_t)MP * 1024}, G); }
}
    GSYNC();

for (int rep_ = 0; rep_ < REP_ATT; ++rep_) {
    attn_prompt(lds, ZQ, ZK, ZG, VTP, P.sinks, OG, G);
    attn_sample(lds, P, ZQ, ZK, ZG, VTS, OG, G);
}
    GSYNC();

for (int rep_ = 0; rep_ < REP_GN1; ++rep_) {
    { pg8::Gemm g{OG, WT_OUT_ATTN, MP, 1024, 1024}; SO.init(MP, 1024, G, blockIdx.x); EpiF32 E{Y, 1024}; pg8::gemm_phase(lds, g, SO, E);
      skinny_gemm(lds, OG + (size_t)MP * 1024, WT_OUT_ATTN, 1024, SkF32{Y + (size_t)MP * 1024}, G); }
}
    GSYNC();
for (int rep_ = 0; rep_ < REP_ROW; ++rep_) {
    resid_rows(P.x_prompt, P.x_sample, Y, P.post_norm, X1, H, G);
}
    GSYNC();
for (int rep_ = 0; rep_ < REP_GN1; ++rep_) {
    { pg8::Gemm g{H, WT_GATE, MP, 1024, 1024}; SO.init(MP, 1024, G, blockIdx.x); EpiGate E{X1, PLE, X2}; pg8::gemm_phase(lds, g, SO, E);
      skinny_gemm(lds, H + (size_t)MP * 1024, WT_GATE, 1024, SkGate{X1 + (size_t)MP * 1024, PLE + (size_t)MP * 1024, X2 + (size_t)MP * 1024}, G); }
}
    GSYNC();
for (int rep_ = 0; rep_ < REP_ROW; ++rep_) {
    rms_rows(X2, X2 + (size_t)MP * 1024, P.pre_norm + 1024, H, G);
}
    GSYNC();
for (int rep_ = 0; rep_ < REP_GIN; ++rep_) {
    { pg8::Gemm g{H, WT_IN_RET, MT, 6144, 1024}; SO.init(MT, 6144, G, blockIdx.x);
      EpiInRet E{ZQ, ZK, ZG, VTP, VTS, TABR}; pg8::gemm_phase(lds, g, SO, E); }
    { pg8::Gemm g{PB + (size_t)MT * 256, WT_PLE + 1024 * 256, MP, 1024, 256}; SO.init(MP, 1024, G, blockIdx.x);
      EpiF32 E{PLE, 1024}; pg8::gemm_phase(lds, g, SO, E);
      skinny_gemm(lds, PB + (size_t)MT * 256 + (size_t)MP * 256, WT_PLE + 1024 * 256, 256, SkF32{PLE + (size_t)MP * 1024}, G); }
}
    GSYNC();
for (int rep_ = 0; rep_ < REP_RA; ++rep_) {
    ret_A(lds, ZQ, ZK, ABUF, KDT, G);
}
    GSYNC();
for (int rep_ = 0; rep_ < REP_RS; ++rep_) {
    for (int u = blockIdx.x; u < 128; u += G) ret_seq_unit(lds, u, ZQ, VTP, ABUF, KDT, ORET, P.out);
}
for (int rep_ = 0; rep_ < REP_RSMP; ++rep_) {
    ret_sample(lds, P, ZQ, ZK, VTS, ORET, (unsigned*)(ws + WS_BAR + 14336) + 64 * rep_);
}
for (int rep_ = 0; rep_ < REP_SYNC; ++rep_) GSYNC();
    GSYNC();
for (int rep_ = 0; rep_ < REP_ROW; ++rep_) {
    ret_gnorm(ORET, ZG, OG, G);
}
    GSYNC();
for (int rep_ = 0; rep_ < REP_GN1; ++rep_) {
    { pg8::Gemm g{OG, WT_OUT_RET, MP, 1024, 2048}; SO.init(MP, 1024, G, blockIdx.x); EpiF32 E{Y, 1024}; pg8::gemm_phase(lds, g, SO, E);
      skinny_gemm(lds, OG + (size_t)MP * 2048, WT_OUT_RET, 2048, SkF32{Y + (size_t)MP * 1024}, G); }
}
    GSYNC();
for (int rep_ = 0; rep_ < REP_ROW; ++rep_) {
    resid_rows(X2, X2 + (size_t)MP * 1024, Y, P.post_norm + 1024, X1, H, G);
}
    GSYNC();
for (int rep_ = 0; rep_ < REP_GN1; ++rep_) {
    { pg8::Gemm g{H, WT_GATE + 1024 * 1024, MP, 1024, 1024}; SO.init(MP, 1024, G, blockIdx.x); EpiGate E{X1, PLE, P.out}; pg8::gemm_phase(lds, g, SO, E);
      skinny_gemm(lds, H + (size_t)MP * 1024, WT_GATE + 1024 * 1024, 1024, SkGate{X1 + (size_t)MP * 1024, PLE + (size_t)MP * 1024, P.out + (size_t)MP * 1024}, G); }
}
}

extern "C" void kernel_launch(void* const* d_in, const int* in_sizes, int n_in, void* d_out, int out_size, void* d_ws, size_t ws_size, hipStream_t stream) {
    static int grid_blocks = 0;
    if (!grid_blocks) {
        int dev = 0, cus = 0, per_cu = 0;
        hipGetDevice(&dev);
        hipDeviceGetAttribute(&cus, hipDeviceAttributeMultiprocessorCount, dev);
        hipFuncSetAttribute((const void*)hybrid_fwd, hipFuncAttributeMaxDynamicSharedMemorySize, LDS_BYTES);
        hipOccupancyMaxActiveBlocksPerMultiprocessor(&per_cu, (const void*)hybrid_fwd, NT, LDS_BYTES);
        if (per_cu < 1) per_cu = 1;
        if (per_cu > 1) per_cu = 1;
        grid_blocks = cus * per_cu;
        if (ws_size < WS_END) fprintf(stderr, "kernel_launch: workspace too small: %zu < %zu\n", ws_size, (size_t)WS_END);
    }
    Params p{};
    p.x_prompt = (const float*)d_in[0]; p.x_sample = (const float*)d_in[1]; p.cache_k = (const float*)d_in[2]; p.cache_v = (const float*)d_in[3]; p.state_ret = (const float*)d_in[4];
    p.p_prompt = (const float*)d_in[5]; p.p_sample = (const float*)d_in[6]; p.pre_norm = (const float*)d_in[7]; p.post_norm = (const float*)d_in[8]; p.w_in_attn = (const float*)d_in[9];
    p.sinks = (const float*)d_in[10]; p.w_out_attn = (const float*)d_in[11]; p.w_in_ret = (const float*)d_in[12]; p.w_out_ret = (const float*)d_in[13]; p.w_ple = (const float*)d_in[14]; p.w_gate = (const float*)d_in[15];
    p.out = (float*)d_out; p.ws = (unsigned char*)d_ws;
    (void)hipMemsetAsync((unsigned char*)d_ws + WS_BAR, 0, 16384, stream);
    void* args[] = {&p};
    hipError_t e = hipLaunchCooperativeKernel((const void*)hybrid_fwd, dim3(grid_blocks), dim3(NT), args, LDS_BYTES, stream);
    if (e != hipSuccess) fprintf(stderr, "cooperative launch failed: %s (grid %d)\n", hipGetErrorString(e), grid_blocks);
}
```

Measured before the change: 1.366 ms.

## Split retention into state scan and parallel output pass; store intermediates in bf16

The fused per-unit retention kernel is split in two. A 128-block scan pass writes the per-chunk inter-chunk states to a bf16 buffer, and the sample-group retention runs concurrently on the remaining blocks. After a grid sync, a 512-item output pass computes intra-chunk and cross-chunk contributions in parallel. Several intermediates (PLE projection, sub-layer outputs Y, retention output ORET) are also stored as bf16 instead of fp32 to cut memory traffic, at the cost of precision and an extra grid sync plus a global round trip for the chunk states.

```diff
diff --git a/kernel.hip b/kernel.hip
--- a/kernel.hip
+++ b/kernel.hip
@@ -18,9 +18,9 @@
 #define REP_GIN 1
 #define REP_ATT 1
 #define REP_RA 1
-#define REP_RS 1
-#define REP_RSMP 1
 #define REP_SYNC 0
+#define REP_R3 1
+#define REP_SCAN 1
 #define REP_ROW 1
 #define REP_GN1 1
 constexpr int LDS_BYTES = 140 * 1024;
@@ -73,6 +73,7 @@
     return v;
 }
 __device__ __forceinline__ int otid() { int t = threadIdx.x; asm volatile("" : "+v"(t)); return t; }
+__device__ __forceinline__ void lds_barrier() { asm volatile("s_waitcnt lgkmcnt(0)" ::: "memory"); __builtin_amdgcn_s_barrier(); asm volatile("" ::: "memory"); }
 __device__ __forceinline__ float ret_lg(int h) { return log1pf(-exp2f(-5.f - (float)h)); }
 
 #define XB_TMO      128
@@ -275,19 +276,34 @@
                     for (int n = 0; n < 2; ++n) *(f32x4*)(rowp + bj * 128 + n * 16) = acc[ai][bj][m][n]; }
     }
 };
-struct EpiGate {
-    const float* X1; const float* PLE; float* O;
+struct EpiB16 {
+    bf16_t* C; int ldc;
     __device__ __forceinline__ static bool swap(const Unit&) { return false; }
     __device__ __forceinline__ void operator()(const f32x4 (&acc)[2][2][4][2], const Unit& u, int wr, int wc, int fr, int fq) const {
         const int row0 = u.pm * 256 + wr * 64 + fr, col0 = u.pn * 256 + wc * 32 + 4 * fq;
 #pragma unroll
         for (int ai = 0; ai < 2; ++ai)
 #pragma unroll
+            for (int m = 0; m < 4; ++m) { bf16_t* rowp = C + (size_t)(row0 + ai * 128 + m * 16) * ldc + col0;
+#pragma unroll
+                for (int bj = 0; bj < 2; ++bj)
+#pragma unroll
+                    for (int n = 0; n < 2; ++n) *(u32x2*)(rowp + bj * 128 + n * 16) = pk4(acc[ai][bj][m][n]); }
+    }
+};
+struct EpiGate {
+    const float* X1; const bf16_t* PLE; float* O;
+    __device__ __forceinline__ static bool swap(const Unit&) { return false; }
+    __device__ __forceinline__ void operator()(const f32x4 (&acc)[2][2][4][2], const Unit& u, int wr, int wc, int fr, int fq) const {
+        const int row0 = u.pm * 256 + wr * 64 + fr, col0 = u.pn * 256 + wc * 32 + 4 * fq;
+#pragma unroll
+        for (int ai = 0; ai < 2; ++ai)
+#pragma unroll
             for (int m = 0; m < 4; ++m) { const size_t ro = (size_t)(row0 + ai * 128 + m * 16) * 1024 + col0;
 #pragma unroll
                 for (int bj = 0; bj < 2; ++bj)
 #pragma unroll
-                    for (int n = 0; n < 2; ++n) { const size_t o = ro + bj * 128 + n * 16; const f32x4 x1 = *(const f32x4*)(X1 + o), pl = *(const f32x4*)(PLE + o), a = acc[ai][bj][m][n]; f32x4 r;
+                    for (int n = 0; n < 2; ++n) { const size_t o = ro + bj * 128 + n * 16; const f32x4 x1 = *(const f32x4*)(X1 + o), a = acc[ai][bj][m][n]; const u32x2 pw = *(const u32x2*)(PLE + o); const f32x4 pl = {bflo(pw.x), bfhi(pw.x), bflo(pw.y), bfhi(pw.y)}; f32x4 r;
 #pragma unroll
                         for (int j = 0; j < 4; ++j) r[j] = x1[j] + sigmoid_f(a[j]) * pl[j];
                         *(f32x4*)(O + o) = r; } }
@@ -448,14 +464,14 @@
         for (int i = 0; i < 4; ++i) { const f32x4 gg = *(const f32x4*)(g + lane * 4 + 256 * i); *(u32x2*)(H + (size_t)row * 1024 + lane * 4 + 256 * i) = pk4(v[i] * rr * gg); }
     }
 }
-__device__ __forceinline__ void resid_rows(const float* __restrict__ Xa, const float* __restrict__ Xb, const float* __restrict__ Y, const float* __restrict__ g, float* __restrict__ X1, bf16_t* __restrict__ H, int G) {
+__device__ __forceinline__ void resid_rows(const float* __restrict__ Xa, const float* __restrict__ Xb, const bf16_t* __restrict__ Y, const float* __restrict__ g, float* __restrict__ X1, bf16_t* __restrict__ H, int G) {
     const int tid_o = otid(), wave = tid_o >> 6, lane = tid_o & 63;
     for (int row = blockIdx.x * 8 + wave; row < MT; row += G * 8) {
         const float* x = row < MP ? Xa + (size_t)row * 1024 : Xb + (size_t)(row - MP) * 1024;
-        const float* y = Y + (size_t)row * 1024;
+        const bf16_t* y = Y + (size_t)row * 1024;
         f32x4 v[4]; float ss = 0.f;
 #pragma unroll
-        for (int i = 0; i < 4; ++i) { v[i] = *(const f32x4*)(y + lane * 4 + 256 * i); ss += v[i][0] * v[i][0] + v[i][1] * v[i][1] + v[i][2] * v[i][2] + v[i][3] * v[i][3]; }
+        for (int i = 0; i < 4; ++i) { const u32x2 yw = *(const u32x2*)(y + lane * 4 + 256 * i); v[i] = (f32x4){bflo(yw.x), bfhi(yw.x), bflo(yw.y), bfhi(yw.y)}; ss += v[i][0] * v[i][0] + v[i][1] * v[i][1] + v[i][2] * v[i][2] + v[i][3] * v[i][3]; }
         ss = wave_sum(ss);
         const float rr = rsqrtf(ss * (1.f / 1024.f) + EPS);
 #pragma unroll
@@ -466,8 +482,9 @@
 
 
 struct SkF32 { float* C; __device__ __forceinline__ void operator()(int row, int col, f32x4 v) const { *(f32x4*)(C + (size_t)row * 1024 + col) = v; } };
-struct SkGate { const float* X1; const float* PLE; float* O;
-    __device__ __forceinline__ void operator()(int row, int col, f32x4 a) const { const size_t o = (size_t)row * 1024 + col; const f32x4 x1 = *(const f32x4*)(X1 + o), pl = *(const f32x4*)(PLE + o); f32x4 r;
+struct SkB16 { bf16_t* C; __device__ __forceinline__ void operator()(int row, int col, f32x4 v) const { *(u32x2*)(C + (size_t)row * 1024 + col) = pk4(v); } };
+struct SkGate { const float* X1; const bf16_t* PLE; float* O;
+    __device__ __forceinline__ void operator()(int row, int col, f32x4 a) const { const size_t o = (size_t)row * 1024 + col; const f32x4 x1 = *(const f32x4*)(X1 + o); const u32x2 pw = *(const u32x2*)(PLE + o); const f32x4 pl = {bflo(pw.x), bfhi(pw.x), bflo(pw.y), bfhi(pw.y)}; f32x4 r;
 #pragma unroll
         for (int j = 0; j < 4; ++j) r[j] = x1[j] + sigmoid_f(a[j]) * pl[j];
         *(f32x4*)(O + o) = r; } };
@@ -681,15 +698,12 @@
     }
 }
 
-__device__ __forceinline__ void ret_seq_unit(LAS unsigned char* lds, int u, const bf16_t* __restrict__ Zq, const bf16_t* __restrict__ vTp, const bf16_t* __restrict__ ABUF, const bf16_t* __restrict__ KDT,
-                                             float* __restrict__ ORET, float* __restrict__ out) {
-    LAS bf16_t* ST = (LAS bf16_t*)lds;
-    LAS bf16_t* VT = (LAS bf16_t*)(lds + 2 * 64 * 264 * 2);
+__device__ __forceinline__ void ret_scan_unit(LAS unsigned char* lds, int u, const bf16_t* __restrict__ vTp, const bf16_t* __restrict__ KDT, bf16_t* __restrict__ SC, float* __restrict__ out) {
+    LAS bf16_t* VT = (LAS bf16_t*)lds;
     const int tid = otid(), w = tid >> 6, lane = tid & 63, l16 = lane & 15, g = lane >> 4;
-    const int xcd = u & 7, jj = u >> 3, bh = xcd * 2 + (jj >> 3), es = jj & 7, b = bh >> 2, h = bh & 3;
-    const float lg = ret_lg(h), g128 = __expf(128.f * lg), gi = __expf((float)(16 * w + l16 + 1) * lg);
+    const int xcd = u & 7, jj = u >> 3, bh = xcd * 2 + (jj >> 3), es = jj & 7, h = bh & 3;
+    const float lg = ret_lg(h), g128 = __expf(128.f * lg);
     __syncthreads();
-    for (int e = tid; e < 64 * 264 / 2; e += NT) ((LAS unsigned*)ST)[e] = 0u;
     const bf16_t* vrow = vTp + ((size_t)bh * 512 + es * 64 + (tid >> 3)) * 4096 + (tid & 7) * 16;
     LAS bf16_t* vdst = VT + (tid >> 3) * 136 + (tid & 7) * 16;
     { const u32x4 a = *(const u32x4*)vrow, bq = *(const u32x4*)(vrow + 8); *(LAS u32x4*)vdst = a; *(LAS u32x4*)(vdst + 8) = bq; }
@@ -698,66 +712,117 @@
     for (int dt = 0; dt < 2; ++dt)
 #pragma unroll
         for (int et = 0; et < 4; ++et) sacc[dt][et] = (f32x4){0.f, 0.f, 0.f, 0.f};
-    const bf16_t* aptr = ABUF + ((size_t)bh * 32 * 128 + 16 * w + l16) * 128 + 8 * g;
-    const bf16_t* qptr = Zq + ((size_t)b * 4096 + 16 * w + l16) * 1024 + h * 256 + 8 * g;
     const bf16_t* kptr = KDT + ((size_t)bh * 32 * 256 + 32 * w + l16) * 128 + 8 * g;
-    float* optr = ORET + ((size_t)b * 4096 + 16 * w + l16) * 2048 + h * 512 + es * 64 + 4 * g;
-    bf16x8 af[4], qf[8], kf[2][4];
-#pragma unroll
-    for (int ks = 0; ks < 4; ++ks) af[ks] = *(const bf16x8*)(aptr + 32 * ks);
-#pragma unroll
-    for (int kd = 0; kd < 8; ++kd) qf[kd] = *(const bf16x8*)(qptr + 32 * kd);
+    bf16_t* scp = SC + (((size_t)bh * 32) * 512 + es * 64 + l16) * 256 + 32 * w + 4 * g;
+    bf16x8 kf[2][4], kn[2][4];
+#pragma unroll
+    for (int dt = 0; dt < 2; ++dt)
+#pragma unroll
+        for (int ks = 0; ks < 4; ++ks) { kf[dt][ks] = *(const bf16x8*)(kptr + dt * 2048 + 32 * ks); kn[dt][ks] = kf[dt][ks]; }
     __syncthreads();
     for (int c = 0; c < 32; ++c) {
         const int buf = c & 1;
+        u32x4 nv0 = {0u, 0u, 0u, 0u}, nv1 = {0u, 0u, 0u, 0u};
+        if (c < 31) { nv0 = *(const u32x4*)(vrow + (c + 1) * 128); nv1 = *(const u32x4*)(vrow + (c + 1) * 128 + 8);
+#pragma unroll
+            for (int dt = 0; dt < 2; ++dt)
+#pragma unroll
+                for (int ks = 0; ks < 4; ++ks) kn[dt][ks] = *(const bf16x8*)(kptr + (size_t)(c + 1) * 256 * 128 + dt * 2048 + 32 * ks); }
+        asm volatile("" ::: "memory");
+        const LAS bf16_t* VTb = VT + buf * 64 * 136;
 #pragma unroll
         for (int dt = 0; dt < 2; ++dt)
 #pragma unroll
-            for (int ks = 0; ks < 4; ++ks) kf[dt][ks] = *(const bf16x8*)(kptr + (size_t)c * 256 * 128 + dt * 2048 + 32 * ks);
-        u32x4 nv0 = {0u, 0u, 0u, 0u}, nv1 = {0u, 0u, 0u, 0u};
-        if (c < 31) { nv0 = *(const u32x4*)(vrow + (c + 1) * 128); nv1 = *(const u32x4*)(vrow + (c + 1) * 128 + 8); }
-        const LAS bf16_t* VTb = VT + buf * 64 * 136; const LAS bf16_t* STb = ST + buf * 64 * 264;
-#pragma unroll
-        for (int et = 0; et < 4; ++et) {
-            f32x4 oin = {0.f, 0.f, 0.f, 0.f}, ocr = {0.f, 0.f, 0.f, 0.f};
-#pragma unroll
-            for (int ks = 0; ks < 4; ++ks) { const bf16x8 vf = *(const LAS bf16x8*)(VTb + (16 * et + l16) * 136 + 32 * ks + 8 * g); oin = __builtin_amdgcn_mfma_f32_16x16x32_bf16(vf, af[ks], oin, 0, 0, 0); }
-#pragma unroll
-            for (int kd = 0; kd < 8; ++kd) { const bf16x8 sf = *(const LAS bf16x8*)(STb + (16 * et + l16) * 264 + 32 * kd + 8 * g); ocr = __builtin_amdgcn_mfma_f32_16x16x32_bf16(sf, qf[kd], ocr, 0, 0, 0); }
-            *(f32x4*)(optr + (size_t)c * 128 * 2048 + 16 * et) = oin + ocr * gi;
+            for (int et = 0; et < 4; ++et) sacc[dt][et] *= g128;
+#pragma unroll
+        for (int et = 0; et < 4; ++et)
+#pragma unroll
+            for (int ks = 0; ks < 4; ++ks) { const bf16x8 vf = *(const LAS bf16x8*)(VTb + (16 * et + l16) * 136 + 32 * ks + 8 * g);
+#pragma unroll
+                for (int dt = 0; dt < 2; ++dt) sacc[dt][et] = __builtin_amdgcn_mfma_f32_16x16x32_bf16(kf[dt][ks], vf, sacc[dt][et], 0, 0, 0); }
+        if (c < 31) {
+#pragma unroll
+            for (int dt = 0; dt < 2; ++dt)
+#pragma unroll
+                for (int et = 0; et < 4; ++et) *(u32x2*)(scp + (size_t)(c + 1) * 512 * 256 + (size_t)(16 * et) * 256 + 16 * dt) = pk4(sacc[dt][et]);
+            LAS bf16_t* d2 = vdst + (buf ^ 1) * 64 * 136; *(LAS u32x4*)d2 = nv0; *(LAS u32x4*)(d2 + 8) = nv1;
         }
-        if (c < 31) {
-#pragma unroll
-            for (int ks = 0; ks < 4; ++ks) af[ks] = *(const bf16x8*)(aptr + (size_t)(c + 1) * 128 * 128 + 32 * ks);
-#pragma unroll
-            for (int kd = 0; kd < 8; ++kd) qf[kd] = *(const bf16x8*)(qptr + (size_t)(c + 1) * 128 * 1024 + 32 * kd);
+        lds_barrier();
+#pragma unroll
+        for (int dt = 0; dt < 2; ++dt)
+#pragma unroll
+            for (int ks = 0; ks < 4; ++ks) kf[dt][ks] = kn[dt][ks];
+    }
+#pragma unroll
+    for (int dt = 0; dt < 2; ++dt)
+#pragma unroll
+        for (int et = 0; et < 4; ++et)
+#pragma unroll
+            for (int r = 0; r < 4; ++r) out[OFF_RSP + ((size_t)bh * 256 + 32 * w + 16 * dt + 4 * g + r) * 512 + es * 64 + 16 * et + l16] = sacc[dt][et][r];
+}
+
+__device__ __forceinline__ void ret_out_items(LAS unsigned char* lds, const bf16_t* __restrict__ Zq, const bf16_t* __restrict__ vTp, const bf16_t* __restrict__ ABUF, const bf16_t* __restrict__ SC, bf16_t* __restrict__ ORET, int G) {
+    LAS bf16_t* VS = (LAS bf16_t*)lds;
+    LAS bf16_t* SS = (LAS bf16_t*)(lds + 2 * 64 * 136 * 2);
+    for (int it = blockIdx.x; it < 512; it += G) {
+        const int tid = otid(), w = tid >> 6, lane = tid & 63, l16 = lane & 15, g = lane >> 4;
+        const int bh = it >> 5, c = it & 31, b = bh >> 2, h = bh & 3;
+        const float lg = ret_lg(h), gi = __expf((float)(16 * w + l16 + 1) * lg);
+        bf16x8 af[4], qf[8];
+        { const bf16_t* aptr = ABUF + (((size_t)bh * 32 + c) * 128 + 16 * w + l16) * 128 + 8 * g;
+          const bf16_t* qptr = Zq + ((size_t)b * 4096 + c * 128 + 16 * w + l16) * 1024 + h * 256 + 8 * g;
+#pragma unroll
+          for (int ks = 0; ks < 4; ++ks) af[ks] = *(const bf16x8*)(aptr + 32 * ks);
+#pragma unroll
+          for (int kd = 0; kd < 8; ++kd) qf[kd] = *(const bf16x8*)(qptr + 32 * kd); }
+        const bf16_t* vsrc = vTp + ((size_t)bh * 512 + (tid >> 4)) * 4096 + c * 128 + (tid & 15) * 8;
+        const bf16_t* ssrc = SC + (((size_t)bh * 32 + c) * 512 + (tid >> 5)) * 256 + (tid & 31) * 8;
+        LAS bf16_t* vd = VS + (tid >> 4) * 136 + (tid & 15) * 8; LAS bf16_t* sd = SS + (tid >> 5) * 264 + (tid & 31) * 8;
+        bf16_t* optr = ORET + ((size_t)b * 4096 + c * 128 + 16 * w + l16) * 2048 + h * 512 + 4 * g;
+        u32x4 rv[2], rs[4];
+#pragma unroll
+        for (int j = 0; j < 2; ++j) rv[j] = *(const u32x4*)(vsrc + (size_t)(32 * j) * 4096);
+#pragma unroll
+        for (int j = 0; j < 4; ++j) rs[j] = *(const u32x4*)(ssrc + (size_t)(16 * j) * 256);
+        __syncthreads();
+#pragma unroll
+        for (int j = 0; j < 2; ++j) *(LAS u32x4*)(vd + 32 * j * 136) = rv[j];
+#pragma unroll
+        for (int j = 0; j < 4; ++j) *(LAS u32x4*)(sd + 16 * j * 264) = rs[j];
+        __syncthreads();
+        for (int es = 0; es < 8; ++es) {
+            const int buf = es & 1;
+            if (es < 7) {
+#pragma unroll
+                for (int j = 0; j < 2; ++j) rv[j] = *(const u32x4*)(vsrc + (size_t)((es + 1) * 64 + 32 * j) * 4096);
+#pragma unroll
+                for (int j = 0; j < 4; ++j) rs[j] = *(const u32x4*)(ssrc + (size_t)((es + 1) * 64 + 16 * j) * 256);
+            }
+            asm volatile("" ::: "memory");
+            const LAS bf16_t* VSb = VS + buf * 64 * 136; const LAS bf16_t* SSb = SS + buf * 64 * 264;
+#pragma unroll
+            for (int et = 0; et < 4; ++et) {
+                f32x4 oin = {0.f, 0.f, 0.f, 0.f}, ocr = {0.f, 0.f, 0.f, 0.f};
+#pragma unroll
+                for (int ks = 0; ks < 4; ++ks) { const bf16x8 vf = *(const LAS bf16x8*)(VSb + (16 * et + l16) * 136 + 32 * ks + 8 * g); oin = __builtin_amdgcn_mfma_f32_16x16x32_bf16(vf, af[ks], oin, 0, 0, 0); }
+                if (c > 0) {
+#pragma unroll
+                    for (int kd = 0; kd < 8; ++kd) { const bf16x8 sf = *(const LAS bf16x8*)(SSb + (16 * et + l16) * 264 + 32 * kd + 8 * g); ocr = __builtin_amdgcn_mfma_f32_16x16x32_bf16(sf, qf[kd], ocr, 0, 0, 0); }
+                }
+                *(u32x2*)(optr + es * 64 + 16 * et) = pk4(oin + ocr * gi);
+            }
+            if (es < 7) {
+#pragma unroll
+                for (int j = 0; j < 2; ++j) *(LAS u32x4*)(vd + ((buf ^ 1) * 64 + 32 * j) * 136) = rv[j];
+#pragma unroll
+                for (int j = 0; j < 4; ++j) *(LAS u32x4*)(sd + ((buf ^ 1) * 64 + 16 * j) * 264) = rs[j];
+            }
+            lds_barrier();
         }
-#pragma unroll
-        for (int dt = 0; dt < 2; ++dt)
-#pragma unroll
-            for (int et = 0; et < 4; ++et) sacc[dt][et] *= g128;
-#pragma unroll
-        for (int et = 0; et < 4; ++et)
-#pragma unroll
-            for (int ks = 0; ks < 4; ++ks) { const bf16x8 vf = *(const LAS bf16x8*)(VTb + (16 * et + l16) * 136 + 32 * ks + 8 * g);
-#pragma unroll
-                for (int dt = 0; dt < 2; ++dt) sacc[dt][et] = __builtin_amdgcn_mfma_f32_16x16x32_bf16(kf[dt][ks], vf, sacc[dt][et], 0, 0, 0); }
-#pragma unroll
-        for (int dt = 0; dt < 2; ++dt)
-#pragma unroll
-            for (int et = 0; et < 4; ++et) *(LAS u32x2*)(ST + ((buf ^ 1) * 64 + 16 * et + l16) * 264 + 32 * w + 16 * dt + 4 * g) = pk4(sacc[dt][et]);
-        if (c < 31) { LAS bf16_t* d2 = vdst + (buf ^ 1) * 64 * 136; *(LAS u32x4*)d2 = nv0; *(LAS u32x4*)(d2 + 8) = nv1; }
-        __syncthreads();
-    }
-#pragma unroll
-    for (int dt = 0; dt < 2; ++dt)
-#pragma unroll
-        for (int et = 0; et < 4; ++et)
-#pragma unroll
-            for (int r = 0; r < 4; ++r) out[OFF_RSP + ((size_t)bh * 256 + 32 * w + 16 * dt + 4 * g + r) * 512 + es * 64 + 16 * et + l16] = sacc[dt][et][r];
-}
-
-__device__ __forceinline__ void ret_sample(LAS unsigned char* lds, const Params& P, const bf16_t* __restrict__ Zq, const bf16_t* __restrict__ Zk, const bf16_t* __restrict__ vTs, float* __restrict__ ORET, unsigned* ctr) {
+    }
+}
+
+__device__ __forceinline__ void ret_sample(LAS unsigned char* lds, const Params& P, const bf16_t* __restrict__ Zq, const bf16_t* __restrict__ Zk, const bf16_t* __restrict__ vTs, bf16_t* __restrict__ ORET, unsigned* ctr, unsigned* done, unsigned target) {
     LAS float* qs = (LAS float*)lds;
     LAS float* kds = qs + 2048;
     LAS float* A8 = kds + 2048;
@@ -766,7 +831,7 @@
     for (;;) {
         const int tid = otid();
         __syncthreads();
-        if (tid == 0) *slot = (int)atomicAdd(ctr, 1u);
+        if (tid == 0) *slot = (done && xb_ld(done) >= target) ? 512 : (int)atomicAdd(ctr, 1u);
         __syncthreads();
         const int it = *slot;
         if (it >= 512) break;
@@ -780,28 +845,35 @@
             if (s <= i) { for (int d = 0; d < 256; ++d) a += qs[d * 8 + i] * kds[d * 8 + s]; a *= ig8; }
             A8[tid] = a; }
         const int eg = tid & 127, dp = tid >> 7, e0 = 4 * eg;
-        float vv[8][4];
+        f32x4 vq[8];
 #pragma unroll
         for (int jj = 0; jj < 4; ++jj) { const u32x4 wv = *(const u32x4*)(vTs + ((size_t)((bs * 4 + h) * 512 + e0 + jj)) * 8);
-            vv[0][jj] = bflo(wv.x); vv[1][jj] = bfhi(wv.x); vv[2][jj] = bflo(wv.y); vv[3][jj] = bfhi(wv.y); vv[4][jj] = bflo(wv.z); vv[5][jj] = bfhi(wv.z); vv[6][jj] = bflo(wv.w); vv[7][jj] = bfhi(wv.w); }
+            vq[0][jj] = bflo(wv.x); vq[1][jj] = bfhi(wv.x); vq[2][jj] = bflo(wv.y); vq[3][jj] = bfhi(wv.y); vq[4][jj] = bflo(wv.z); vq[5][jj] = bfhi(wv.z); vq[6][jj] = bflo(wv.w); vq[7][jj] = bfhi(wv.w); }
         f32x4 cr[8];
 #pragma unroll
         for (int i = 0; i < 8; ++i) cr[i] = (f32x4){0.f, 0.f, 0.f, 0.f};
-        const size_t sbase = ((size_t)(bs * 4 + h) * 256) * 512 + e0;
-#pragma unroll 8
-        for (int dd = 0; dd < 64; ++dd) {
-            const int d = dp * 64 + dd;
-            const f32x4 st = *(const f32x4*)(P.state_ret + sbase + (size_t)d * 512);
-            const f32x4 qa = *(const LAS f32x4*)(qs + d * 8), qb = *(const LAS f32x4*)(qs + d * 8 + 4), ka = *(const LAS f32x4*)(kds + d * 8), kb = *(const LAS f32x4*)(kds + d * 8 + 4);
-            const float q8[8] = {qa[0], qa[1], qa[2], qa[3], qb[0], qb[1], qb[2], qb[3]}, k8[8] = {ka[0], ka[1], ka[2], ka[3], kb[0], kb[1], kb[2], kb[3]};
-            f32x4 ns = st * g8;
-#pragma unroll
-            for (int s = 0; s < 8; ++s)
-#pragma unroll
-                for (int jj = 0; jj < 4; ++jj) ns[jj] += k8[s] * vv[s][jj];
-            *(f32x4*)(P.out + OFF_RSS + sbase + (size_t)d * 512) = ns;
-#pragma unroll
-            for (int i = 0; i < 8; ++i) cr[i] += st * q8[i];
+        const size_t sbase = ((size_t)(bs * 4 + h) * 256 + dp * 64) * 512 + e0;
+        const float* __restrict__ sp = P.state_ret + sbase; float* __restrict__ op = P.out + OFF_RSS + sbase;
+        f32x4 sta[8];
+#pragma unroll
+        for (int j = 0; j < 8; ++j) sta[j] = __builtin_nontemporal_load((const f32x4*)(sp + (size_t)j * 512));
+#pragma unroll 1
+        for (int d0 = 0; d0 < 64; d0 += 8) {
+            const bool more = d0 + 8 < 64;
+#pragma unroll
+            for (int j = 0; j < 8; ++j) {
+                const int d = dp * 64 + d0 + j; const f32x4 st = sta[j];
+                if (more) sta[j] = __builtin_nontemporal_load((const f32x4*)(sp + (size_t)(d0 + 8 + j) * 512));
+                const f32x4 qa = *(const LAS f32x4*)(qs + d * 8), qb = *(const LAS f32x4*)(qs + d * 8 + 4), ka = *(const LAS f32x4*)(kds + d * 8), kb = *(const LAS f32x4*)(kds + d * 8 + 4);
+                const float q8[8] = {qa[0], qa[1], qa[2], qa[3], qb[0], qb[1], qb[2], qb[3]}, k8[8] = {ka[0], ka[1], ka[2], ka[3], kb[0], kb[1], kb[2], kb[3]};
+                f32x4 ns = st * g8;
+#pragma unroll
+                for (int s2 = 0; s2 < 8; ++s2) ns += vq[s2] * k8[s2];
+                __builtin_nontemporal_store(ns, (f32x4*)(op + (size_t)(d0 + j) * 512));
+#pragma unroll
+                for (int i = 0; i < 8; ++i) cr[i] += st * q8[i];
+                asm volatile("" ::: "memory");
+            }
         }
 #pragma unroll
         for (int i = 0; i < 8; ++i) *(LAS f32x4*)(red + (dp * 8 + i) * 512 + e0) = cr[i];
@@ -815,16 +887,16 @@
               const float v8[8] = {bflo(wv.x), bfhi(wv.x), bflo(wv.y), bfhi(wv.y), bflo(wv.z), bfhi(wv.z), bflo(wv.w), bfhi(wv.w)};
 #pragma unroll
               for (int s = 0; s < 8; ++s) o[jj] += A8[i * 8 + s] * v8[s]; }
-          float* dst = ORET + (size_t)(MP + bs * 8 + i) * 2048 + h * 512 + e8;
-          *(f32x4*)dst = (f32x4){o[0], o[1], o[2], o[3]}; *(f32x4*)(dst + 4) = (f32x4){o[4], o[5], o[6], o[7]}; }
-    }
-}
-
-__device__ __forceinline__ void ret_gnorm(const float* __restrict__ ORET, const bf16_t* __restrict__ Zg, bf16_t* __restrict__ OG, int G) {
+          bf16_t* dst = ORET + (size_t)(MP + bs * 8 + i) * 2048 + h * 512 + e8;
+          u32x4 ow; ow.x = cvt_pk_bf16(o[0], o[1]); ow.y = cvt_pk_bf16(o[2], o[3]); ow.z = cvt_pk_bf16(o[4], o[5]); ow.w = cvt_pk_bf16(o[6], o[7]); *(u32x4*)dst = ow; }
+    }
+}
+
+__device__ __forceinline__ void ret_gnorm(const bf16_t* __restrict__ ORET, const bf16_t* __restrict__ Zg, bf16_t* __restrict__ OG, int G) {
     const int tid_o = otid(), wave = tid_o >> 6, lane = tid_o & 63;
     for (int task = blockIdx.x * 8 + wave; task < MT * 4; task += G * 8) {
         const size_t o = (size_t)(task >> 2) * 2048 + (task & 3) * 512 + lane * 8;
-        const f32x4 a = *(const f32x4*)(ORET + o), b = *(const f32x4*)(ORET + o + 4);
+        const u32x4 ow = *(const u32x4*)(ORET + o); const f32x4 a = {bflo(ow.x), bfhi(ow.x), bflo(ow.y), bfhi(ow.y)}, b = {bflo(ow.z), bfhi(ow.z), bflo(ow.w), bfhi(ow.w)};
         const float mu = wave_sum(a[0] + a[1] + a[2] + a[3] + b[0] + b[1] + b[2] + b[3]) * (1.f / 512.f);
         const f32x4 da = a - mu, db = b - mu;
         const float var = wave_sum(da[0] * da[0] + da[1] * da[1] + da[2] * da[2] + da[3] * da[3] + db[0] * db[0] + db[1] * db[1] + db[2] * db[2] + db[3] * db[3]) * (1.f / 512.f);
@@ -847,9 +919,10 @@
     bf16_t* WT_GATE = (bf16_t*)(ws + WS_WT_GATE); bf16_t* WT_PLE = (bf16_t*)(ws + WS_WT_PLE);
     float* TABA = (float*)(ws + WS_TABA); float* TABR = (float*)(ws + WS_TABR);
     bf16_t* H = (bf16_t*)(ws + WS_H); bf16_t* PB = (bf16_t*)(ws + WS_PB);
-    float* PLE = (float*)(ws + WS_PLE); float* Y = (float*)(ws + WS_Y); float* X1 = (float*)(ws + WS_X1); float* X2 = (float*)(ws + WS_X2);
+    bf16_t* PLE = (bf16_t*)(ws + WS_PLE); bf16_t* Y = (bf16_t*)(ws + WS_Y); float* X1 = (float*)(ws + WS_X1); float* X2 = (float*)(ws + WS_X2);
     bf16_t* OG = (bf16_t*)(ws + WS_OG); bf16_t* ZQ = (bf16_t*)(ws + WS_ZQ); bf16_t* ZK = (bf16_t*)(ws + WS_ZK); bf16_t* ZG = (bf16_t*)(ws + WS_ZG);
-    bf16_t* VTP = (bf16_t*)(ws + WS_VTP); bf16_t* VTS = (bf16_t*)(ws + WS_VTS); bf16_t* ABUF = (bf16_t*)(ws + WS_ABUF); bf16_t* KDT = (bf16_t*)(ws + WS_KDT); float* ORET = (float*)(ws + WS_ORET);
+    bf16_t* VTP = (bf16_t*)(ws + WS_VTP); bf16_t* VTS = (bf16_t*)(ws + WS_VTS); bf16_t* ABUF = (bf16_t*)(ws + WS_ABUF); bf16_t* KDT = (bf16_t*)(ws + WS_KDT); bf16_t* ORET = (bf16_t*)(ws + WS_ORET);
+    bf16_t* SC = (bf16_t*)(ws + WS_Y);
     pg8::StaticOrder SO;
     volatile LAS unsigned* bst = (volatile LAS unsigned*)(lds + LDS_BYTES - 16);
     if (tid < 4) bst[tid] = 0u;
@@ -887,8 +960,8 @@
     { pg8::Gemm g{H, WT_IN_ATTN, MT, 2560, 1024}; SO.init(MT, 2560, G, blockIdx.x);
       EpiInAttn E{ZQ, ZK, ZG, VTP, VTS, TABA, P.out}; pg8::gemm_phase(lds, g, SO, E); }
     { pg8::Gemm g{PB, WT_PLE, MP, 1024, 256}; SO.init(MP, 1024, G, blockIdx.x);
-      EpiF32 E{PLE, 1024}; pg8::gemm_phase(lds, g, SO, E);
-      skinny_gemm(lds, PB + (size_t)MP * 256, WT_PLE, 256, SkF32{PLE + (size_t)MP * 1024}, G); }
+      EpiB16 E{PLE, 1024}; pg8::gemm_phase(lds, g, SO, E);
+      skinny_gemm(lds, PB + (size_t)MP * 256, WT_PLE, 256, SkB16{PLE + (size_t)MP * 1024}, G); }
 }
     GSYNC();
 
@@ -899,8 +972,8 @@
     GSYNC();
 
 for (int rep_ = 0; rep_ < REP_GN1; ++rep_) {
-    { pg8::Gemm g{OG, WT_OUT_ATTN, MP, 1024, 1024}; SO.init(MP, 1024, G, blockIdx.x); EpiF32 E{Y, 1024}; pg8::gemm_phase(lds, g, SO, E);
-      skinny_gemm(lds, OG + (size_t)MP * 1024, WT_OUT_ATTN, 1024, SkF32{Y + (size_t)MP * 1024}, G); }
+    { pg8::Gemm g{OG, WT_OUT_ATTN, MP, 1024, 1024}; SO.init(MP, 1024, G, blockIdx.x); EpiB16 E{Y, 1024}; pg8::gemm_phase(lds, g, SO, E);
+      skinny_gemm(lds, OG + (size_t)MP * 1024, WT_OUT_ATTN, 1024, SkB16{Y + (size_t)MP * 1024}, G); }
 }
     GSYNC();
 for (int rep_ = 0; rep_ < REP_ROW; ++rep_) {
@@ -920,20 +993,21 @@
     { pg8::Gemm g{H, WT_IN_RET, MT, 6144, 1024}; SO.init(MT, 6144, G, blockIdx.x);
       EpiInRet E{ZQ, ZK, ZG, VTP, VTS, TABR}; pg8::gemm_phase(lds, g, SO, E); }
     { pg8::Gemm g{PB + (size_t)MT * 256, WT_PLE + 1024 * 256, MP, 1024, 256}; SO.init(MP, 1024, G, blockIdx.x);
-      EpiF32 E{PLE, 1024}; pg8::gemm_phase(lds, g, SO, E);
-      skinny_gemm(lds, PB + (size_t)MT * 256 + (size_t)MP * 256, WT_PLE + 1024 * 256, 256, SkF32{PLE + (size_t)MP * 1024}, G); }
+      EpiB16 E{PLE, 1024}; pg8::gemm_phase(lds, g, SO, E);
+      skinny_gemm(lds, PB + (size_t)MT * 256 + (size_t)MP * 256, WT_PLE + 1024 * 256, 256, SkB16{PLE + (size_t)MP * 1024}, G); }
 }
     GSYNC();
 for (int rep_ = 0; rep_ < REP_RA; ++rep_) {
     ret_A(lds, ZQ, ZK, ABUF, KDT, G);
 }
     GSYNC();
-for (int rep_ = 0; rep_ < REP_RS; ++rep_) {
-    for (int u = blockIdx.x; u < 128; u += G) ret_seq_unit(lds, u, ZQ, VTP, ABUF, KDT, ORET, P.out);
-}
-for (int rep_ = 0; rep_ < REP_RSMP; ++rep_) {
-    ret_sample(lds, P, ZQ, ZK, VTS, ORET, (unsigned*)(ws + WS_BAR + 14336) + 64 * rep_);
-}
+    { unsigned* ctr = (unsigned*)(ws + WS_BAR + 14336); unsigned* done = ctr + 64;
+      const unsigned nscan = G < 128 ? (unsigned)G : 128u;
+      if (blockIdx.x < 128) { for (int rep_ = 0; rep_ < REP_SCAN; ++rep_) for (int u = blockIdx.x; u < 128; u += G) ret_scan_unit(lds, u, VTP, KDT, SC, P.out); if (tid == 0) xb_add(done, 1u); }
+      else ret_sample(lds, P, ZQ, ZK, VTS, ORET, ctr, done, nscan);
+      GSYNC();
+      for (int rep_ = 0; rep_ < REP_R3; ++rep_) ret_out_items(lds, ZQ, VTP, ABUF, SC, ORET, G);
+      ret_sample(lds, P, ZQ, ZK, VTS, ORET, ctr, nullptr, 0u); }
 for (int rep_ = 0; rep_ < REP_SYNC; ++rep_) GSYNC();
     GSYNC();
 for (int rep_ = 0; rep_ < REP_ROW; ++rep_) {
@@ -941,8 +1015,8 @@
 }
     GSYNC();
 for (int rep_ = 0; rep_ < REP_GN1; ++rep_) {
-    { pg8::Gemm g{OG, WT_OUT_RET, MP, 1024, 2048}; SO.init(MP, 1024, G, blockIdx.x); EpiF32 E{Y, 1024}; pg8::gemm_phase(lds, g, SO, E);
-      skinny_gemm(lds, OG + (size_t)MP * 2048, WT_OUT_RET, 2048, SkF32{Y + (size_t)MP * 1024}, G); }
+    { pg8::Gemm g{OG, WT_OUT_RET, MP, 1024, 2048}; SO.init(MP, 1024, G, blockIdx.x); EpiB16 E{Y, 1024}; pg8::gemm_phase(lds, g, SO, E);
+      skinny_gemm(lds, OG + (size_t)MP * 2048, WT_OUT_RET, 2048, SkB16{Y + (size_t)MP * 1024}, G); }
 }
     GSYNC();
 for (int rep_ = 0; rep_ < REP_ROW; ++rep_) {
```

Result: faster. 1.292 ms (-5.4%).
